# Kernel tuning notes

Hardware: AMD Instinct MI355X
Metric: run time of the kernel (lower is better)

Reference implementation:

```python
"""Two consecutive layers of a hybrid bidirectional trunk for a latent diffusion /
flow-matching generator with an un-noised context prefix.

Inputs:
  x      (BATCH, SEQ, D_MODEL)      noisy latent tokens (flattened grid, GRID_W columns)
  c      (BATCH, D_MODEL)           per-sample conditioning vector
  ctx    (BATCH, CTX_LEN, D_MODEL)  context tokens (plain sequence, no positions)
  c_ctx  (D_MODEL,)                 learned modulation vector used for context tokens
  all per-layer parameters are stacked on a leading DEPTH axis
Output:
  (BATCH, SEQ, D_MODEL) latent stream after DEPTH layers.

Each layer: half-step SwiGLU -> parallel gated token mixing (differential attention,
bidirectional Mamba-2 SSD, bidirectional S5) -> half-step SwiGLU. Every sub-layer is
adaLN-modulated (shift/scale/gate) and followed by a DeepNorm post-LayerNorm.
"""
import math
import jax
import jax.numpy as jnp
from jax import lax
import numpy as np

D_MODEL = 2048
BATCH = 4
SEQ = 4096
DEPTH = 2

GRID_W = 64
CTX_LEN = 256

DN_ALPHA = (2 * DEPTH) ** 0.25
DN_BETA = (8 * DEPTH) ** -0.25
N_SUB = 3
N_MOD = 3 * N_SUB
FFN_HALF = 0.5
D_FF = 5632
LN_EPS = 1e-5
RMS_EPS = 1e-6

BRANCH_W = D_MODEL // 2
N_BRANCH = 3

ATT_DH = 64
ATT_DV = 2 * ATT_DH
ATT_HEADS = BRANCH_W // ATT_DV
ATT_QK_W = ATT_HEADS * 2 * ATT_DH
ATT_BLOCK = 128
ROPE_BASE = 10000.0
ROPE_FREQS = ATT_DH // 4
LAMBDA_INIT_BASE = 0.8
LAMBDA_INIT_SPAN = 0.6
LAMBDA_INIT_RATE = 0.3

SSD_P = 64
SSD_HEADS = BRANCH_W // SSD_P
SSD_GROUPS = 4
SSD_HPG = SSD_HEADS // SSD_GROUPS
SSD_N = 128
SSD_CONV = 5
SSD_CHUNK = 128
SSD_INNER = SSD_HEADS * SSD_P
SSD_BC_W = SSD_GROUPS * SSD_N
SSD_XBC_W = SSD_INNER + 2 * SSD_BC_W
SSD_NORM_GROUP = SSD_INNER // SSD_GROUPS

S5_CH = BRANCH_W
S5_GROUP_CH = 16
S5_GROUPS = S5_CH // S5_GROUP_CH
S5_N = 64

IN_SPLITS = (ATT_QK_W, ATT_QK_W, ATT_HEADS * ATT_DV, SSD_INNER, SSD_XBC_W,
             2 * SSD_HEADS, S5_CH, N_BRANCH * D_MODEL)
IN_COLS = sum(IN_SPLITS)


def split_cols(t, sizes):
    cuts = [int(v) for v in np.cumsum(sizes)[:-1]]
    return jnp.split(t, cuts, axis=-1)


def flip_time(t, direction):
    return jnp.flip(t, axis=1) if direction else t


def layer_norm(t, g, b):
    tf = t.astype(jnp.float32)
    mu = jnp.mean(tf, axis=-1, keepdims=True)
    var = jnp.mean(jnp.square(tf - mu), axis=-1, keepdims=True)
    return ((tf - mu) * lax.rsqrt(var + LN_EPS) * g + b).astype(t.dtype)


def rms_norm(t, w):
    tf = t.astype(jnp.float32)
    return (tf * lax.rsqrt(jnp.mean(jnp.square(tf), axis=-1, keepdims=True) + RMS_EPS) * w).astype(t.dtype)


def swiglu(h, w1, w3, w2):
    return (jax.nn.silu(h @ w1) * (h @ w3)) @ w2


def adaln(m, j):
    return m[..., 3 * j, :], m[..., 3 * j + 1, :], m[..., 3 * j + 2, :]


def modulate(t, shift, scale):
    return t * (1.0 + scale) + shift


def post_norm(t, update, g, b):
    return layer_norm(DN_ALPHA * t + update, g, b)


def half_ffn(t, m, j, w1, w3, w2, g, b):
    shift, scale, gate = adaln(m, j)
    return post_norm(t, FFN_HALF * gate * swiglu(modulate(t, shift, scale), w1, w3, w2), g, b)


def axial_rope_tables(seq_len):
    rows = seq_len // GRID_W
    row = jnp.repeat(jnp.arange(rows), GRID_W)
    col = jnp.tile(jnp.arange(GRID_W), rows)
    inv = ROPE_BASE ** (-jnp.arange(ROPE_FREQS, dtype=jnp.float32) / ROPE_FREQS)
    ang = jnp.stack([row[:, None] * inv, col[:, None] * inv], axis=1)
    return jnp.cos(ang), jnp.sin(ang)


def apply_axial_rope(t, cos, sin):
    tr = t.astype(jnp.float32).reshape(*t.shape[:-1], 2, 2, ROPE_FREQS)
    t1, t2 = tr[..., 0, :], tr[..., 1, :]
    cs, sn = cos[:, None, None], sin[:, None, None]
    out = jnp.stack([t1 * cs - t2 * sn, t2 * cs + t1 * sn], axis=-2)
    return out.reshape(t.shape).astype(t.dtype)


def diff_attention(q, k, v, qc, kc, vc, lam_vec, subln_w, lam_init):
    bsz, seq = q.shape[:2]
    cos, sin = axial_rope_tables(seq)
    q = apply_axial_rope(q, cos, sin)
    k = apply_axial_rope(k, cos, sin)
    lv = lam_vec.astype(jnp.float32)
    lam = jnp.exp(jnp.sum(lv[0] * lv[1])) - jnp.exp(jnp.sum(lv[2] * lv[3])) + lam_init
    k_all = jnp.concatenate([kc, k], axis=1)
    v_all = jnp.concatenate([vc, v], axis=1)

    def attend(qb, kk, vv):
        s = jnp.einsum('bqhjd,bkhjd->bhjqk', qb, kk, preferred_element_type=jnp.float32) * (ATT_DH ** -0.5)
        p = jax.nn.softmax(s, axis=-1)
        a = p[:, :, 0] - lam * p[:, :, 1]
        return jnp.einsum('bhqk,bkhe->bqhe', a.astype(vv.dtype), vv)

    n_blk = seq // ATT_BLOCK
    q_blocks = q.reshape(bsz, n_blk, ATT_BLOCK, ATT_HEADS, 2, ATT_DH).swapaxes(0, 1)
    o = lax.map(lambda qb: attend(qb, k_all, v_all), q_blocks)
    o = o.swapaxes(0, 1).reshape(bsz, seq, ATT_HEADS, ATT_DV)
    oc = attend(qc, kc, vc)

    def heads_out(t):
        return (rms_norm(t, subln_w) * (1.0 - lam_init)).reshape(*t.shape[:2], ATT_HEADS * ATT_DV)

    return heads_out(o), heads_out(oc)


def dwconv_centred(u, w, b):
    out = lax.conv_general_dilated(
        u, w[:, None, :].astype(u.dtype), window_strides=(1,),
        padding=((SSD_CONV // 2, SSD_CONV // 2),),
        dimension_numbers=('NWC', 'WIO', 'NWC'), feature_group_count=u.shape[-1])
    return out + b.astype(u.dtype)


def ssd_chunked(xs, dt, a, bm, cm, h0):
    """xs (B,T,G,E,P), dt (B,T,G,E) f32, a (G,E), bm/cm (B,T,G,N), h0 (B,G,E,P,N).
    h_t = exp(dt_t a) h_{t-1} + dt_t B_t x_t ;  y_t = C_t h_t.  Returns y (B,T,G,E,P), h_T."""
    bsz, T, G, E, P = xs.shape
    N = bm.shape[-1]
    L = SSD_CHUNK
    nc = T // L
    f32 = jnp.float32
    xdt = (xs.astype(f32) * dt[..., None]).reshape(bsz, nc, L, G, E, P)
    bc = bm.astype(f32).reshape(bsz, nc, L, G, N)
    cc = cm.astype(f32).reshape(bsz, nc, L, G, N)
    da = (dt * a).reshape(bsz, nc, L, G, E).transpose(0, 1, 3, 4, 2)
    da_cs = jnp.cumsum(da, axis=-1)
    seg = da_cs[..., :, None] - da_cs[..., None, :]
    lower = jnp.tril(jnp.ones((L, L), dtype=bool))
    decay = jnp.where(lower, jnp.exp(jnp.where(lower, seg, 0.0)), 0.0)
    cb = jnp.einsum('bclgn,bcsgn->bcgls', cc, bc)
    y_diag = jnp.einsum('bcgels,bcsgep->bclgep', cb[:, :, :, None] * decay, xdt)
    to_end = jnp.exp(da_cs[..., -1:] - da_cs).transpose(0, 1, 4, 2, 3)
    states = jnp.einsum('bclgn,bclgep->bcgepn', bc, xdt * to_end[..., None])
    chunk_decay = jnp.exp(da_cs[..., -1])

    def carry_step(h, inp):
        dec, st = inp
        return h * dec[..., None, None] + st, h

    h_last, h_prev = lax.scan(carry_step, h0.astype(f32),
                              (chunk_decay.swapaxes(0, 1), states.swapaxes(0, 1)))
    h_prev = h_prev.swapaxes(0, 1)
    from_start = jnp.exp(da_cs).transpose(0, 1, 4, 2, 3)[..., None]
    y_off = jnp.einsum('bclgn,bcgepn->bclgep', cc, h_prev) * from_start
    return (y_diag + y_off).reshape(bsz, T, G, E, P), h_last


def mamba2_mixer(z, xbc, dt, zc, xbcc, dtc, conv_w, conv_b, a_log, dt_bias, d_skip, norm_w):
    f32 = jnp.float32
    a = -jnp.exp(a_log.astype(f32)).reshape(2, SSD_GROUPS, SSD_HPG)
    dsk = d_skip.astype(f32).reshape(SSD_GROUPS, SSD_HPG, 1)

    def prep(xbc_t, dt_t):
        bsz, T = xbc_t.shape[:2]
        xbc_t = jax.nn.silu(dwconv_centred(xbc_t, conv_w, conv_b))
        xs, bm, cm = split_cols(xbc_t, (SSD_INNER, SSD_BC_W, SSD_BC_W))
        xs = xs.reshape(bsz, T, SSD_GROUPS, SSD_HPG, SSD_P)
        bm = bm.reshape(bsz, T, SSD_GROUPS, SSD_N)
        cm = cm.reshape(bsz, T, SSD_GROUPS, SSD_N)
        dts = jax.nn.softplus(dt_t.astype(f32).reshape(bsz, T, 2, SSD_GROUPS, SSD_HPG)
                              + dt_bias.astype(f32).reshape(2, SSD_GROUPS, SSD_HPG))
        return xs, bm, cm, dts

    xs, bm, cm, dts = prep(xbc, dt)
    xsc, bmc, cmc, dtsc = prep(xbcc, dtc)
    y = xs.astype(f32) * dsk
    yc = xsc.astype(f32) * dsk
    h0 = jnp.zeros((xs.shape[0], SSD_GROUPS, SSD_HPG, SSD_P, SSD_N), f32)
    for direction in range(2):
        fl = lambda t: flip_time(t, direction)
        y_c, h_c = ssd_chunked(fl(xsc), fl(dtsc[:, :, direction]), a[direction], fl(bmc), fl(cmc), h0)
        y_l, _ = ssd_chunked(fl(xs), fl(dts[:, :, direction]), a[direction], fl(bm), fl(cm), h_c)
        yc = yc + fl(y_c)
        y = y + fl(y_l)

    def gate_norm(y_t, z_t):
        bsz, T = z_t.shape[:2]
        gated = y_t.reshape(bsz, T, SSD_INNER) * jax.nn.silu(z_t.astype(f32))
        normed = rms_norm(gated.reshape(bsz, T, SSD_GROUPS, SSD_NORM_GROUP),
                          norm_w.reshape(SSD_GROUPS, SSD_NORM_GROUP))
        return normed.reshape(bsz, T, SSD_INNER).astype(z_t.dtype)

    return gate_norm(y, z), gate_norm(yc, zc)


def complex_affine_combine(e1, e2):
    a1r, a1i, b1r, b1i = e1
    a2r, a2i, b2r, b2i = e2
    return (a1r * a2r - a1i * a2i, a1r * a2i + a1i * a2r,
            a2r * b1r - a2i * b1i + b2r, a2r * b1i + a2i * b1r + b2i)


def s5_scan(u, lam_re, lam_im, log_step, b_re, b_im, c_re, c_im, h0_re, h0_im):
    """u (B,T,G,16) f32; lam (G,N); log_step (G,); b (G,N,16); c (G,16,N); h0 (B,G,N).
    Returns Re(C h_t) (B,T,G,16) and the final complex state."""
    T = u.shape[1]
    step = jnp.exp(log_step)[:, None]
    mag = jnp.exp(lam_re * step)
    ang = lam_im * step
    ab_re, ab_im = mag * jnp.cos(ang), mag * jnp.sin(ang)
    den = lam_re * lam_re + lam_im * lam_im
    k_re = ((ab_re - 1.0) * lam_re + ab_im * lam_im) / den
    k_im = (ab_im * lam_re - (ab_re - 1.0) * lam_im) / den
    bb_re = k_re[..., None] * b_re - k_im[..., None] * b_im
    bb_im = k_re[..., None] * b_im + k_im[..., None] * b_re
    bu_re = jnp.einsum('btgh,gnh->btgn', u, bb_re)
    bu_im = jnp.einsum('btgh,gnh->btgn', u, bb_im)
    a_re = jnp.broadcast_to(ab_re, (1, T) + ab_re.shape)
    a_im = jnp.broadcast_to(ab_im, (1, T) + ab_im.shape)
    p_re, p_im, h_re, h_im = lax.associative_scan(
        complex_affine_combine, (a_re, a_im, bu_re, bu_im), axis=1)
    h_re, h_im = (h_re + p_re * h0_re[:, None] - p_im * h0_im[:, None],
                  h_im + p_re * h0_im[:, None] + p_im * h0_re[:, None])
    y = jnp.einsum('btgn,ghn->btgh', h_re, c_re) - jnp.einsum('btgn,ghn->btgh', h_im, c_im)
    return y, h_re[:, -1], h_im[:, -1]


def s5_mixer(u, uc, lam_re, lam_im, log_step, b_re, b_im, c_re, c_im, d_skip, glu_w, glu_b):
    f32 = jnp.float32
    grp = lambda t: t.astype(f32).reshape(*t.shape[:2], S5_GROUPS, S5_GROUP_CH)
    ug, ucg = grp(u), grp(uc)
    dsk = d_skip.astype(f32).reshape(S5_GROUPS, S5_GROUP_CH)
    y, yc = ug * dsk, ucg * dsk
    zeros = jnp.zeros((u.shape[0], S5_GROUPS, S5_N), f32)
    for direction in range(2):
        fl = lambda t: flip_time(t, direction)
        prm = [t[direction].astype(f32) for t in (lam_re, lam_im, log_step, b_re, b_im, c_re, c_im)]
        y_c, hc_re, hc_im = s5_scan(fl(ucg), *prm, zeros, zeros)
        y_l, _, _ = s5_scan(fl(ug), *prm, hc_re, hc_im)
        yc = yc + fl(y_c)
        y = y + fl(y_l)

    def glu(t):
        t = jax.nn.gelu(t.reshape(*t.shape[:2], S5_CH))
        return (t * jax.nn.sigmoid(t @ glu_w + glu_b)).astype(u.dtype)

    return glu(y), glu(yc)


def token_mixer(h, hc, w_in, att_lam, att_subln, lam_init, conv_w, conv_b, a_log, dt_bias,
                ssd_d, ssd_norm, lam_re, lam_im, log_step, b_re, b_im, c_re, c_im,
                s5_d, glu_w, glu_b, w_branch, w_out):
    q, k, v, z, xbc, dt, u, g = split_cols(h @ w_in, IN_SPLITS)
    qc, kc, vc, zc, xbcc, dtc, uc, gc = split_cols(hc @ w_in, IN_SPLITS)
    qk_heads = lambda t: t.reshape(*t.shape[:2], ATT_HEADS, 2, ATT_DH)
    v_heads = lambda t: t.reshape(*t.shape[:2], ATT_HEADS, ATT_DV)
    o_att, oc_att = diff_attention(qk_heads(q), qk_heads(k), v_heads(v),
                                   qk_heads(qc), qk_heads(kc), v_heads(vc),
                                   att_lam, att_subln, lam_init)
    o_ssd, oc_ssd = mamba2_mixer(z, xbc, dt, zc, xbcc, dtc, conv_w, conv_b, a_log, dt_bias, ssd_d, ssd_norm)
    o_s5, oc_s5 = s5_mixer(u, uc, lam_re, lam_im, log_step, b_re, b_im, c_re, c_im, s5_d, glu_w, glu_b)

    def merge(branches, gate_logits):
        br = jnp.stack([t.astype(gate_logits.dtype) for t in branches], axis=-2)
        gates = jax.nn.sigmoid(gate_logits.reshape(*gate_logits.shape[:-1], N_BRANCH, D_MODEL))
        mixed = jnp.sum(gates * jnp.einsum('btjc,jcd->btjd', br, w_branch), axis=-2)
        return mixed @ w_out

    return merge((o_att, o_ssd, o_s5), g), merge((oc_att, oc_ssd, oc_s5), gc)


def setup_inputs(seed: int = 0) -> dict:
    key = jax.random.key(seed)
    keys = jax.random.split(key, 40)
    kit = iter(range(40))
    f32 = jnp.float32
    L, D = DEPTH, D_MODEL

    def nrm(shape, scale):
        return jax.random.normal(keys[next(kit)], shape, f32) * scale

    def unif(shape, lo, hi):
        return jax.random.uniform(keys[next(kit)], shape, f32, lo, hi)

    x = nrm((BATCH, SEQ, D), 1.0)
    c = nrm((BATCH, D), 1.0)
    ctx = nrm((BATCH, CTX_LEN, D), 1.0)
    c_ctx = nrm((D,), 1.0)
    w_mod = nrm((L, D, N_MOD * D), D ** -0.5)
    b_mod = nrm((L, N_MOD * D), 0.01)
    ln_g = 1.0 + nrm((L, N_SUB, D), 0.02)
    ln_b = nrm((L, N_SUB, D), 0.02)
    ffn_w1 = nrm((L, 2, D, D_FF), D ** -0.5)
    ffn_w3 = nrm((L, 2, D, D_FF), D ** -0.5)
    ffn_w2 = nrm((L, 2, D_FF, D), DN_BETA * D_FF ** -0.5)
    w_in = nrm((L, D, IN_COLS), D ** -0.5)
    att_lam = nrm((L, 4, ATT_DH), 0.1)
    att_subln = 1.0 + nrm((L, ATT_DV), 0.02)
    ssd_conv_w = nrm((L, SSD_CONV, SSD_XBC_W), SSD_CONV ** -0.5)
    ssd_conv_b = nrm((L, SSD_XBC_W), 0.01)
    ssd_a_log = jnp.log(unif((L, 2, SSD_HEADS), 1.0, 16.0))
    dt0 = jnp.exp(unif((L, 2, SSD_HEADS), math.log(1e-3), math.log(1e-1)))
    ssd_dt_bias = dt0 + jnp.log(-jnp.expm1(-dt0))
    ssd_d = 1.0 + nrm((L, SSD_HEADS), 0.02)
    ssd_norm = 1.0 + nrm((L, SSD_INNER), 0.02)
    s5_lam_re = -0.5 * jnp.exp(nrm((L, 2, S5_GROUPS, S5_N), 0.02))
    s5_lam_im = math.pi * jnp.arange(S5_N, dtype=f32) + nrm((L, 2, S5_GROUPS, S5_N), 0.01)
    s5_log_step = unif((L, 2, S5_GROUPS), math.log(1e-3), math.log(1e-1))
    s5_b_re = nrm((L, 2, S5_GROUPS, S5_N, S5_GROUP_CH), (2 * S5_GROUP_CH) ** -0.5)
    s5_b_im = nrm((L, 2, S5_GROUPS, S5_N, S5_GROUP_CH), (2 * S5_GROUP_CH) ** -0.5)
    s5_c_re = nrm((L, 2, S5_GROUPS, S5_GROUP_CH, S5_N), S5_N ** -0.5)
    s5_c_im = nrm((L, 2, S5_GROUPS, S5_GROUP_CH, S5_N), S5_N ** -0.5)
    s5_d = nrm((L, S5_CH), 1.0)
    s5_glu_w = nrm((L, S5_CH, S5_CH), S5_CH ** -0.5)
    s5_glu_b = nrm((L, S5_CH), 0.01)
    w_branch = nrm((L, N_BRANCH, BRANCH_W, D), DN_BETA * BRANCH_W ** -0.5)
    w_out = nrm((L, D, D), DN_BETA * D ** -0.5)
    return {"x": x, "c": c, "ctx": ctx, "c_ctx": c_ctx, "w_mod": w_mod, "b_mod": b_mod,
            "ln_g": ln_g, "ln_b": ln_b, "ffn_w1": ffn_w1, "ffn_w3": ffn_w3, "ffn_w2": ffn_w2,
            "w_in": w_in, "att_lam": att_lam, "att_subln": att_subln,
            "ssd_conv_w": ssd_conv_w, "ssd_conv_b": ssd_conv_b, "ssd_a_log": ssd_a_log,
            "ssd_dt_bias": ssd_dt_bias, "ssd_d": ssd_d, "ssd_norm": ssd_norm,
            "s5_lam_re": s5_lam_re, "s5_lam_im": s5_lam_im, "s5_log_step": s5_log_step,
            "s5_b_re": s5_b_re, "s5_b_im": s5_b_im, "s5_c_re": s5_c_re, "s5_c_im": s5_c_im,
            "s5_d": s5_d, "s5_glu_w": s5_glu_w, "s5_glu_b": s5_glu_b,
            "w_branch": w_branch, "w_out": w_out}


def reference(x, c, ctx, c_ctx, w_mod, b_mod, ln_g, ln_b, ffn_w1, ffn_w3, ffn_w2, w_in,
              att_lam, att_subln, ssd_conv_w, ssd_conv_b, ssd_a_log, ssd_dt_bias, ssd_d, ssd_norm,
              s5_lam_re, s5_lam_im, s5_log_step, s5_b_re, s5_b_im, s5_c_re, s5_c_im,
              s5_d, s5_glu_w, s5_glu_b, w_branch, w_out):
    h, hc = x, ctx
    for i in range(DEPTH):
        mod = (jax.nn.silu(c) @ w_mod[i] + b_mod[i]).reshape(c.shape[0], 1, N_MOD, D_MODEL)
        mod_c = (jax.nn.silu(c_ctx) @ w_mod[i] + b_mod[i]).reshape(N_MOD, D_MODEL)
        lam_init = LAMBDA_INIT_BASE - LAMBDA_INIT_SPAN * math.exp(-LAMBDA_INIT_RATE * i)
        h = half_ffn(h, mod, 0, ffn_w1[i, 0], ffn_w3[i, 0], ffn_w2[i, 0], ln_g[i, 0], ln_b[i, 0])
        hc = half_ffn(hc, mod_c, 0, ffn_w1[i, 0], ffn_w3[i, 0], ffn_w2[i, 0], ln_g[i, 0], ln_b[i, 0])
        sh, sc, gt = adaln(mod, 1)
        shc, scc, gtc = adaln(mod_c, 1)
        y, yc = token_mixer(modulate(h, sh, sc), modulate(hc, shc, scc), w_in[i],
                            att_lam[i], att_subln[i], lam_init,
                            ssd_conv_w[i], ssd_conv_b[i], ssd_a_log[i], ssd_dt_bias[i], ssd_d[i], ssd_norm[i],
                            s5_lam_re[i], s5_lam_im[i], s5_log_step[i], s5_b_re[i], s5_b_im[i],
                            s5_c_re[i], s5_c_im[i], s5_d[i], s5_glu_w[i], s5_glu_b[i],
                            w_branch[i], w_out[i])
        h = post_norm(h, gt * y, ln_g[i, 1], ln_b[i, 1])
        h = half_ffn(h, mod, 2, ffn_w1[i, 1], ffn_w3[i, 1], ffn_w2[i, 1], ln_g[i, 2], ln_b[i, 2])
        if i + 1 < DEPTH:
            hc = post_norm(hc, gtc * yc, ln_g[i, 1], ln_b[i, 1])
            hc = half_ffn(hc, mod_c, 2, ffn_w1[i, 1], ffn_w3[i, 1], ffn_w2[i, 1], ln_g[i, 2], ln_b[i, 2])
    return h
```

## Files before the change

### kernel.hip

```cpp
#include <hip/hip_runtime.h>
#include <hip/hip_bf16.h>
#include <cstdio>
#include <cstdint>
#include <cmath>

#ifndef MK_PER_PHASE
#define MK_PER_PHASE 0
#endif

#define LAS __attribute__((address_space(3)))
#define GAS __attribute__((address_space(1)))
typedef unsigned short bf16_t;
typedef short bf16x8 __attribute__((ext_vector_type(8)));
typedef float f32x4 __attribute__((ext_vector_type(4)));
typedef float f32x2 __attribute__((ext_vector_type(2)));
typedef float f32x16 __attribute__((ext_vector_type(16)));
typedef unsigned u32x4 __attribute__((ext_vector_type(4)));
typedef unsigned u32x2 __attribute__((ext_vector_type(2)));
typedef short s16x4 __attribute__((ext_vector_type(4)));

constexpr int NB = 4, SEQ = 4096, CTX = 256, RB = SEQ + CTX  , R = NB * RB  , NPAN = R / 256  , PPB = RB / 256  ;
constexpr int D = 2048, DFF = 5632, N13 = 2 * DFF, NMOD = 9 * D  ;
constexpr int LDP = 13312;
constexpr int NIN = 13568;
constexpr int PQ = 0, PK = 1024, PV = 2048, PZ = 3072, PX = 4096, PU = 6144, PG = 7168;
constexpr float DN_ALPHA = 1.41421356237309515f;
constexpr float LN_EPS = 1e-5f, RMS_EPS = 1e-6f;
constexpr float QSCALE = 0.125f * 1.4426950408889634f;

constexpr size_t MiB = 1u << 20;
constexpr size_t WS_CTL = 0, CTL_ZERO_BYTES = 1 * MiB;
constexpr size_t WS_MOD = 1 * MiB;
constexpr size_t WS_ROPE = 2 * MiB;
constexpr size_t WS_STATS = 2 * MiB + 65536;
constexpr size_t WS_IDENT = 2 * MiB + 262144;
constexpr size_t WS_MODP = 3 * MiB;
constexpr size_t WS_DT = 15 * MiB;
constexpr size_t WS_H = 18 * MiB;
constexpr size_t WS_HC = WS_H + 68 * MiB;
constexpr size_t WS_HM = 154 * MiB;
constexpr size_t WS_PROJ = 222 * MiB;
constexpr size_t WS_O = 664 * MiB;
constexpr size_t WS_YD = 732 * MiB;
constexpr size_t WS_YS = 800 * MiB;
constexpr size_t WS_W = 868 * MiB;
constexpr size_t W_13 = 0, W_2 = 88 * MiB, W_IN = 132 * MiB, W_B = 185 * MiB, W_O = 197 * MiB, W_GLU = 205 * MiB;
constexpr size_t WS_S5ST = 1075 * MiB;
constexpr size_t WS_S5H = 1143 * MiB;
constexpr size_t WS_S5M = 1183 * MiB;
constexpr size_t WS_S5A = 1207 * MiB;
constexpr size_t WS_GQ0 = WS_O + 34 * MiB, WS_GQ1 = WS_YS + 34 * MiB, WS_GQ2 = 1208 * MiB;
constexpr size_t WS_END = 1242 * MiB;
__device__ __forceinline__ size_t gq_off(int j) { return j == 0 ? WS_GQ0 : (j == 1 ? WS_GQ1 : WS_GQ2); }
constexpr int S5M = 1088;
constexpr int CW_BAR = 4096;

__device__ __forceinline__ unsigned cvt_pk_bf16(float lo, float hi) { unsigned r; asm volatile("v_cvt_pk_bf16_f32 %0, %1, %2" : "=v"(r) : "v"(lo), "v"(hi)); return r; }
__device__ __forceinline__ float bflo(unsigned u) { return __uint_as_float(u << 16); }
__device__ __forceinline__ float bfhi(unsigned u) { return __uint_as_float(u & 0xffff0000u); }
__device__ __forceinline__ float bf1(bf16_t h) { return __uint_as_float((unsigned)h << 16); }
typedef _Float16 h16x2 __attribute__((ext_vector_type(2)));
typedef _Float16 h16x4 __attribute__((ext_vector_type(4)));
__device__ __forceinline__ f32x4 ld_h4(const _Float16* p) { const h16x4 h = *(const h16x4*)p; return (f32x4){(float)h[0], (float)h[1], (float)h[2], (float)h[3]}; }
__device__ __forceinline__ void st_h4(_Float16* p, f32x4 v) { h16x4 h; h[0] = (_Float16)v[0]; h[1] = (_Float16)v[1]; h[2] = (_Float16)v[2]; h[3] = (_Float16)v[3]; *(h16x4*)p = h; }
__device__ __forceinline__ float sigmoidf_(float x) { return __builtin_amdgcn_rcpf(1.0f + __builtin_amdgcn_exp2f(-1.4426950408889634f * x)); }
__device__ __forceinline__ float siluf_(float x) { return x * sigmoidf_(x); }
__device__ __forceinline__ int lane_now() { int l; asm volatile("v_mbcnt_lo_u32_b32 %0, -1, 0\n\tv_mbcnt_hi_u32_b32 %0, -1, %0" : "=v"(l)); return l; }
__device__ __forceinline__ float shx(float v, int m, int lane) { return __int_as_float(__builtin_amdgcn_ds_bpermute((lane ^ m) << 2, __float_as_int(v))); }
__device__ __forceinline__ float wave_sum(float v, int lane) {
#pragma unroll
    for (int o = 1; o < 64; o <<= 1) v += shx(v, o, lane);
    return v;
}
#define LDS_WAIT() asm volatile("s_waitcnt lgkmcnt(0)" ::: "memory")
#define VM_WAIT() asm volatile("s_waitcnt vmcnt(0)" ::: "memory")

namespace pg8 {
constexpr int BM = 256, BK = 64, HALF = 128, HTB = HALF * BK * 2, STAGE_BYTES = 8 * HTB, NXCD = 8, WGM = 8, PPB_ = 17;
__host__ __device__ __forceinline__ int lds_byte(int r, int c) { const int st = (r >> 4) * 2 + (c >> 5), rr = r & 15, cc = c & 31, ob = rr * 64 + cc * 2; return st * 1024 + (ob ^ (((ob >> 9) & 1) << 5)); }
__host__ __device__ __forceinline__ void stage_rc(int b, int& R_, int& C_) { const int st = b / 1024, sb = b % 1024, swz = sb ^ (((sb >> 9) & 1) << 5); R_ = (st >> 1) * 16 + swz / 64; C_ = (st & 1) * 32 + (swz % 64) / 2; }

struct Unit { int pm, pn, aux, kt; const char* a; const char* b; };
struct Gemm { int lda, ldb, K; };

__device__ __forceinline__ void xcd_remap(int L, int nM, int nN, int& pm, int& pn) {
    const int nwg = nM * nN; int wgid = L;
    { const int q = nwg / NXCD, r = nwg % NXCD, xcd = wgid % NXCD, off = wgid / NXCD; wgid = (xcd < r ? xcd * (q + 1) : r * (q + 1) + (xcd - r) * q) + off; }
    const int nig = WGM * nN, gid = wgid / nig, fm = gid * WGM, gsz = (nM - fm) < WGM ? (nM - fm) : WGM;
    pm = fm + ((wgid % nig) % gsz); pn = (wgid % nig) / gsz;
}
struct StaticOrder {
    int nM, nN, nwg, G, c, kt, latonly, nctx; const char* A; const char* B; size_t tA, tB;
    __device__ __forceinline__ void init(int nM_, int nN_, int G_, int c_, const void* A_, int lda, const void* B_, int ldb, int K, int latonly_ = 0, int nctx_ = 0) { nM = nM_; nN = nN_; nwg = nM * nN; G = G_; c = c_; kt = K / BK; latonly = latonly_; nctx = nctx_;
        A = (const char*)A_; B = (const char*)B_; tA = (size_t)BM * lda * 2; tB = (size_t)BM * ldb * 2; }
    __device__ __forceinline__ bool next(int i, Unit& u) const {
        const long L = (long)i * G + c;
        if (L < nwg) { xcd_remap((int)L, nM, nN, u.pm, u.pn); if (latonly) u.pm += (u.pm >> 4) + 1; u.aux = 0; u.kt = kt; u.a = A + (size_t)u.pm * tA; u.b = B + (size_t)u.pn * tB; return true; }
        const int x = (int)(L - nwg); if (x >= nctx) return false;
        const int q = x & 3, t2 = x >> 2; u.pm = PPB_ * (t2 / nN); u.pn = t2 % nN; u.aux = 1; u.kt = kt >> 2;
        u.a = A + (size_t)u.pm * tA + (size_t)q * (kt >> 2) * BK * 2; u.b = B + (size_t)u.pn * tB + (size_t)q * (kt >> 2) * BK * 2; return true;
    }
};
template <class Epi, class Sched, int AMODE = 0, bool HOOK = false>
__device__ __forceinline__ void gemm_phase(LAS unsigned char* lds, const Gemm g, const Sched& S, const Epi& E, const int tid) {
    const int wid = __builtin_amdgcn_readfirstlane(tid >> 6), lane = tid & 63, wr = wid >> 2, wc = wid & 3, fr = lane & 15, fq = lane >> 4;
    unsigned voffA[2], voffB[2];
#pragma unroll
    for (int i = 0; i < 2; ++i) { int R_, C_; stage_rc(tid * 16 + i * 8192, R_, C_);
        voffA[i] = (AMODE == 1) ? (unsigned)((R_ * 16 + (C_ >> 4)) * LDP + (C_ & 15)) * 2u : (unsigned)(R_ * g.lda + C_) * 2u; voffB[i] = (unsigned)(R_ * g.ldb + C_) * 2u; }
    const size_t kstep = (size_t)(BK * 2), kstepA = (AMODE == 1) ? (size_t)(4 * LDP * 2) : kstep;
    const size_t hstepA = (AMODE == 1) ? (size_t)HALF * 16 * LDP * 2 : (size_t)HALF * g.lda * 2, hstepB = (size_t)HALF * g.ldb * 2;
    const unsigned ldsw = (unsigned)wid * 1024u;
    const int aoff = lds_byte(wr * 64 + fr, fq * 8), boff = lds_byte(wc * 32 + fr, fq * 8);
#define PG8_SA(b, h) (((b) * 2 + (h)) * HTB)
#define PG8_SB(b, h) ((4 + (b) * 2 + (h)) * HTB)
#define PG8_STAGE(bufoff, gbase, voff) do { _Pragma("unroll") for (int _i = 0; _i < 2; ++_i) \
        __builtin_amdgcn_global_load_lds((const unsigned*)((const char*)(gbase) + (voff)[_i]), (LAS unsigned*)(lds + (bufoff) + ldsw + _i * 8192), 16, 0, 0); } while (0)
#define PG8_LDA(dst, b, h) do { _Pragma("unroll") for (int m = 0; m < 4; ++m) _Pragma("unroll") for (int k = 0; k < 2; ++k) dst[m][k] = *(const LAS bf16x8*)(lds + PG8_SA(b, h) + aoff + m * 2048 + k * 1024); } while (0)
#define PG8_LDB(dst, b, h) do { _Pragma("unroll") for (int n = 0; n < 2; ++n) _Pragma("unroll") for (int k = 0; k < 2; ++k) dst[n][k] = *(const LAS bf16x8*)(lds + PG8_SB(b, h) + boff + n * 2048 + k * 1024); } while (0)
#define PG8_MMA(ai, bj, At, Bt) do { __builtin_amdgcn_s_setprio(1); _Pragma("unroll") for (int m = 0; m < 4; ++m) _Pragma("unroll") for (int n = 0; n < 2; ++n) _Pragma("unroll") for (int k = 0; k < 2; ++k) \
        acc[ai][bj][m][n] = __builtin_amdgcn_mfma_f32_16x16x32_bf16(Bt[n][k], At[m][k], acc[ai][bj][m][n], 0, 0, 0); __builtin_amdgcn_s_setprio(0); } while (0)
#define PG8_WAIT_V(n) asm volatile("s_waitcnt vmcnt(" #n ")" ::: "memory")
#define PG8_WAIT_L(n) asm volatile("s_waitcnt lgkmcnt(" #n ")" ::: "memory")
#define PG8_BAR __builtin_amdgcn_s_barrier()
#define PG8_SCHED __builtin_amdgcn_sched_barrier(0)
    Unit cur, nxt; int ui = 0;
    if (!S.next(0, cur)) return;
    f32x4 acc[2][2][4][2];
#pragma unroll
    for (int a = 0; a < 2; ++a)
#pragma unroll
        for (int b = 0; b < 2; ++b)
#pragma unroll
            for (int m = 0; m < 4; ++m)
#pragma unroll
                for (int n = 0; n < 2; ++n) acc[a][b][m][n] = (f32x4){0.f, 0.f, 0.f, 0.f};
    bf16x8 At[4][2], B0[2][2], B1[2][2];
    const char* cA = cur.a; const char* cB = cur.b;
    PG8_STAGE(PG8_SB(0, 0), cB, voffB); PG8_STAGE(PG8_SB(0, 1), cB + hstepB, voffB); PG8_STAGE(PG8_SA(0, 0), cA, voffA); PG8_STAGE(PG8_SA(0, 1), cA + hstepA, voffA);
    if (wr == 1) PG8_BAR;
    PG8_WAIT_V(2); PG8_BAR;
    PG8_STAGE(PG8_SB(1, 0), cB + kstep, voffB); PG8_STAGE(PG8_SA(1, 0), cA + kstepA, voffA); PG8_STAGE(PG8_SB(1, 1), cB + hstepB + kstep, voffB);
    PG8_WAIT_V(6); PG8_BAR;
    for (;;) {
        const bool has_next = S.next(ui + 1, nxt);
        const char* nA = has_next ? nxt.a : cA; const char* nB = has_next ? nxt.b : cB;
        const int nt = cur.kt;
        for (int t = 0; t < nt; t += 2) {
            const bool last = (t == nt - 2);
            if constexpr (HOOK) { if (t == 16 || t == 32) E.mid(acc, cur, t >> 4, wr, wc); }
            const char* a1 = cA + (size_t)(t + 1) * kstepA;
            const char* a2 = last ? nA : cA + (size_t)(t + 2) * kstepA; const char* b2 = last ? nB : cB + (size_t)(t + 2) * kstep;
            const char* a3 = a2 + kstepA; const char* b3 = b2 + kstep;
            PG8_LDB(B0, 0, 0); PG8_LDB(B1, 0, 1); PG8_SCHED; PG8_LDA(At, 0, 0); PG8_STAGE(PG8_SA(1, 1), a1 + hstepA, voffA);
            PG8_WAIT_V(8); PG8_WAIT_L(0); PG8_BAR; PG8_MMA(0, 0, At, B0); PG8_MMA(0, 1, At, B1); PG8_BAR; PG8_SCHED;
            PG8_LDA(At, 0, 1); PG8_STAGE(PG8_SB(0, 0), b2, voffB); PG8_STAGE(PG8_SB(0, 1), b2 + hstepB, voffB); PG8_STAGE(PG8_SA(0, 0), a2, voffA);
            PG8_WAIT_V(8); PG8_WAIT_L(0); PG8_BAR; PG8_MMA(1, 0, At, B0); PG8_MMA(1, 1, At, B1); PG8_BAR; PG8_SCHED;
            PG8_LDB(B0, 1, 0); PG8_LDB(B1, 1, 1); PG8_SCHED; PG8_LDA(At, 1, 0); PG8_STAGE(PG8_SA(0, 1), a2 + hstepA, voffA);
            PG8_WAIT_V(8); PG8_WAIT_L(0); PG8_BAR; PG8_MMA(0, 0, At, B0); PG8_MMA(0, 1, At, B1); PG8_BAR; PG8_SCHED;
            PG8_LDA(At, 1, 1); PG8_STAGE(PG8_SB(1, 0), b3, voffB); PG8_STAGE(PG8_SB(1, 1), b3 + hstepB, voffB); PG8_STAGE(PG8_SA(1, 0), a3, voffA);
            PG8_WAIT_V(8); PG8_WAIT_L(0); PG8_BAR; PG8_MMA(1, 0, At, B0); PG8_MMA(1, 1, At, B1); PG8_BAR; PG8_SCHED;
        }
        if (wr == 0) PG8_BAR;
        E(acc, cur, wr, wc, fr, fq);
        if (!has_next) break;
#pragma unroll
        for (int a = 0; a < 2; ++a)
#pragma unroll
            for (int b = 0; b < 2; ++b)
#pragma unroll
                for (int m = 0; m < 4; ++m)
#pragma unroll
                    for (int n = 0; n < 2; ++n) acc[a][b][m][n] = (f32x4){0.f, 0.f, 0.f, 0.f};
        cur = nxt; cA = nA; cB = nB; ++ui;
        if (wr == 1) PG8_BAR;
    }
    PG8_WAIT_V(0);
    PG8_BAR;
#undef PG8_SA
#undef PG8_SB
#undef PG8_STAGE
#undef PG8_LDA
#undef PG8_LDB
#undef PG8_MMA
#undef PG8_WAIT_V
#undef PG8_WAIT_L
#undef PG8_BAR
#undef PG8_SCHED
}
}

struct EpiSwiGLU {
    bf16_t* O;
    __device__ __forceinline__ void operator()(const f32x4 (&acc)[2][2][4][2], const pg8::Unit& u, int wr, int wc, int, int) const { const int ln_ = lane_now(); const int fr = ln_ & 15, fq = ln_ >> 4;
        const int row0 = u.pm * 256 + wr * 64 + fr, hc0 = u.pn * 128 + wc * 16 + 4 * fq;
#pragma unroll
        for (int ai = 0; ai < 2; ++ai)
#pragma unroll
            for (int m = 0; m < 4; ++m) { bf16_t* rowp = O + (size_t)(row0 + ai * 128 + m * 16) * DFF + hc0;
#pragma unroll
                for (int bj = 0; bj < 2; ++bj) { const f32x4 a = acc[ai][bj][m][0], b = acc[ai][bj][m][1];
                    u32x2 w; w.x = cvt_pk_bf16(siluf_(a[0]) * b[0], siluf_(a[1]) * b[1]); w.y = cvt_pk_bf16(siluf_(a[2]) * b[2], siluf_(a[3]) * b[3]);
                    *(u32x2*)(rowp + bj * 64) = w; } }
    }
};
struct EpiResid {
    _Float16* H; float* HC; const float* gate; const float* lng; const float* lnb; const float* stats;
    __device__ __forceinline__ void operator()(const f32x4 (&acc)[2][2][4][2], const pg8::Unit& u, int wr, int wc, int, int) const { const int ln_ = lane_now(); const int fr = ln_ & 15, fq = ln_ >> 4;
        const int pp = u.pm % PPB, mi = (pp == 0) ? 4 : (u.pm / PPB);
        const int rl0 = wr * 64 + fr, col0 = u.pn * 256 + wc * 32 + 4 * fq;
        if (u.aux) {
            float* hc = HC + (size_t)(u.pm / PPB) * 256 * D;
#pragma unroll
            for (int bj = 0; bj < 2; ++bj)
#pragma unroll
                for (int n = 0; n < 2; ++n) { const f32x4 gv = *(const f32x4*)(gate + (size_t)mi * NMOD + col0 + bj * 128 + n * 16);
#pragma unroll
                    for (int ai = 0; ai < 2; ++ai)
#pragma unroll
                        for (int m = 0; m < 4; ++m) { float* p = hc + (size_t)(rl0 + ai * 128 + m * 16) * D + col0 + bj * 128 + n * 16; const f32x4 v = gv * acc[ai][bj][m][n];
                            unsafeAtomicAdd(p, v[0]); unsafeAtomicAdd(p + 1, v[1]); unsafeAtomicAdd(p + 2, v[2]); unsafeAtomicAdd(p + 3, v[3]); } }
            return;
        }
        f32x2 st[2][4];
#pragma unroll
        for (int ai = 0; ai < 2; ++ai)
#pragma unroll
            for (int m = 0; m < 4; ++m) st[ai][m] = *(const f32x2*)(stats + (size_t)(u.pm * 256 + rl0 + ai * 128 + m * 16) * 2);
#pragma unroll
        for (int bj = 0; bj < 2; ++bj) {
            h16x4 tv[2][2][4];
#pragma unroll
            for (int n = 0; n < 2; ++n)
#pragma unroll
                for (int ai = 0; ai < 2; ++ai)
#pragma unroll
                    for (int m = 0; m < 4; ++m) tv[n][ai][m] = *(const h16x4*)(H + (size_t)(u.pm * 256 + rl0 + ai * 128 + m * 16) * D + col0 + bj * 128 + n * 16);
#pragma unroll
            for (int n = 0; n < 2; ++n) { const int c = col0 + bj * 128 + n * 16; const f32x4 gv = *(const f32x4*)(gate + (size_t)mi * NMOD + c);
                const f32x4 g4 = *(const f32x4*)(lng + c) * DN_ALPHA, b4 = *(const f32x4*)(lnb + c) * DN_ALPHA;
#pragma unroll
                for (int ai = 0; ai < 2; ++ai)
#pragma unroll
                    for (int m = 0; m < 4; ++m) { const h16x4 h = tv[n][ai][m]; const f32x4 t = (f32x4){(float)h[0], (float)h[1], (float)h[2], (float)h[3]};
                        st_h4(H + (size_t)(u.pm * 256 + rl0 + ai * 128 + m * 16) * D + c, (t - st[ai][m].x) * st[ai][m].y * g4 + b4 + gv * acc[ai][bj][m][n]); } }
            asm volatile("" ::: "memory"); }
    }
};
struct EpiProj {
    bf16_t* P; float* DT; const float* rc; const float* rs; bf16_t* U2;
    __device__ __forceinline__ void operator()(const f32x4 (&acc)[2][2][4][2], const pg8::Unit& u, int wr, int wc, int, int) const { const int ln_ = lane_now(); const int fr = ln_ & 15, fq = ln_ >> 4;
        const int pp = u.pm % PPB; const int row0 = u.pm * 256 + wr * 64 + fr;
        const int pn = u.pn;
        if (pn == 52) {
            if (wc == 0) {
#pragma unroll
                for (int ai = 0; ai < 2; ++ai)
#pragma unroll
                    for (int m = 0; m < 4; ++m)
#pragma unroll
                        for (int n = 0; n < 2; ++n) *(f32x4*)(DT + (size_t)(row0 + ai * 128 + m * 16) * 32 + n * 16 + 4 * fq) = acc[ai][0][m][n];
            }
            return;
        }
        if (pn >= 28) {
            const int jg = (pn - 28) >> 3, pnd = (pn - 28) & 7;
            unsigned char* gq = (unsigned char*)P - WS_PROJ + gq_off(jg) + ((size_t)((u.pm * 8 + pnd) * 512 + (wr * 4 + wc) * 64 + ln_)) * 128;
#pragma unroll
            for (int ai = 0; ai < 2; ++ai)
#pragma unroll
                for (int m = 0; m < 4; ++m) { u32x4 w;
#pragma unroll
                    for (int bj = 0; bj < 2; ++bj)
#pragma unroll
                        for (int n = 0; n < 2; ++n) { const f32x4 v = acc[ai][bj][m][n]; unsigned q = 0;
#pragma unroll
                            for (int e = 0; e < 4; ++e) q |= (unsigned)fmaxf(__builtin_rintf(sigmoidf_(v[e]) * 255.0f), 1.0f) << (8 * e);
                            w[bj * 2 + n] = q; }
                    *(u32x4*)(gq + (ai * 4 + m) * 16) = w; }
            return;
        }
        const int col0 = pn * 256 + wc * 32 + 4 * fq;
        const int mode = (pn < 8) ? ((pp != 0) ? 1 : 0) : ((pn >= 12 && pn < 16) ? 2 : 0);
        const float sc = (pn < 4) ? QSCALE : 1.0f;
#pragma unroll
        for (int ai = 0; ai < 2; ++ai)
#pragma unroll
            for (int m = 0; m < 4; ++m) { const int rl = ai * 128 + wr * 64 + m * 16 + fr; bf16_t* rowp = P + (size_t)(u.pm * 256 + rl) * LDP + col0;
                f32x4 cs = (f32x4){1.f, 1.f, 1.f, 1.f}, sn = (f32x4){0.f, 0.f, 0.f, 0.f};
                if (mode == 1) { const int t = (pp - 1) * 256 + rl; const int pos = (wc & 1) ? (t & 63) : (t >> 6); cs = *(const f32x4*)(rc + pos * 16 + 4 * fq); sn = *(const f32x4*)(rs + pos * 16 + 4 * fq); }
#pragma unroll
                for (int bj = 0; bj < 2; ++bj) { f32x4 v0 = acc[ai][bj][m][0], v1 = acc[ai][bj][m][1];
                    if (mode == 1) { const f32x4 o0 = v0 * cs - v1 * sn, o1 = v1 * cs + v0 * sn; v0 = o0; v1 = o1; }
                    else if (mode == 2) {
#pragma unroll
                        for (int e = 0; e < 4; ++e) { v0[e] = siluf_(v0[e]); v1[e] = siluf_(v1[e]); } }
                    if (pn >= 24 && pn < 28) {
                        bf16_t* u2 = U2 + ((size_t)(((pn - 24) * 256 + bj * 128 + wc * 32) >> 4) * R + (size_t)(u.pm * 256 + rl)) * 16 + 4 * fq;
                        u32x2 a0, a1; a0.x = cvt_pk_bf16(v0[0], v0[1]); a0.y = cvt_pk_bf16(v0[2], v0[3]); a1.x = cvt_pk_bf16(v1[0], v1[1]); a1.y = cvt_pk_bf16(v1[2], v1[3]);
                        *(u32x2*)u2 = a0; *(u32x2*)(u2 + (size_t)R * 16) = a1; continue; }
                    v0 = v0 * sc; v1 = v1 * sc;
                    u32x2 w0, w1; w0.x = cvt_pk_bf16(v0[0], v0[1]); w0.y = cvt_pk_bf16(v0[2], v0[3]); w1.x = cvt_pk_bf16(v1[0], v1[1]); w1.y = cvt_pk_bf16(v1[2], v1[3]);
                    *(u32x2*)(rowp + bj * 128) = w0; *(u32x2*)(rowp + bj * 128 + 16) = w1; } }
    }
};
struct EpiGlu {
    bf16_t* P; const float* bias;
    __device__ __forceinline__ void operator()(const f32x4 (&acc)[2][2][4][2], const pg8::Unit& u, int wr, int wc, int, int) const { const int ln_ = lane_now(); const int fr = ln_ & 15, fq = ln_ >> 4;
        const int row0 = u.pm * 256 + wr * 64 + fr, col0 = u.pn * 256 + wc * 32 + 4 * fq;
#pragma unroll
        for (int ai = 0; ai < 2; ++ai)
#pragma unroll
            for (int m = 0; m < 4; ++m) { bf16_t* rowp = P + (size_t)(row0 + ai * 128 + m * 16) * LDP;
#pragma unroll
                for (int bj = 0; bj < 2; ++bj)
#pragma unroll
                    for (int n = 0; n < 2; ++n) { const int c = col0 + bj * 128 + n * 16; const f32x4 bv = *(const f32x4*)(bias + c); const u32x2 tv = *(const u32x2*)(rowp + PU + c);
                        const f32x4 a = acc[ai][bj][m][n] + bv; u32x2 w;
                        w.x = cvt_pk_bf16(bflo(tv.x) * sigmoidf_(a[0]), bfhi(tv.x) * sigmoidf_(a[1])); w.y = cvt_pk_bf16(bflo(tv.y) * sigmoidf_(a[2]), bfhi(tv.y) * sigmoidf_(a[3]));
                        *(u32x2*)(rowp + PK + c) = w; } }
    }
};
struct EpiMerge {
    const bf16_t* P; bf16_t* MIXB;
    static __device__ __forceinline__ int jmap(int seg) { return seg == 0 ? 0 : (seg == 1 ? 2 : 1); }
    __device__ __forceinline__ const unsigned char* gbase(const pg8::Unit& u, int seg, int wr, int wc, int ln_) const {
        return (const unsigned char*)P - WS_PROJ + gq_off(jmap(seg)) + ((size_t)((u.pm * 8 + u.pn) * 512 + (wr * 4 + wc) * 64 + ln_)) * 128; }
    __device__ __forceinline__ void mid(f32x4 (&acc)[2][2][4][2], const pg8::Unit& u, int seg, int wr, int wc) const {
        const int ln_ = lane_now(); const unsigned char* ga = gbase(u, seg - 1, wr, wc, ln_); const unsigned char* gb = gbase(u, seg, wr, wc, ln_);
        u32x4 a[2][4], b[2][4];
#pragma unroll
        for (int ai = 0; ai < 2; ++ai)
#pragma unroll
            for (int m = 0; m < 4; ++m) { a[ai][m] = *(const u32x4*)(ga + (ai * 4 + m) * 16); b[ai][m] = *(const u32x4*)(gb + (ai * 4 + m) * 16); }
        asm volatile("s_waitcnt vmcnt(0)" ::: "memory");
#pragma unroll
        for (int ai = 0; ai < 2; ++ai)
#pragma unroll
            for (int m = 0; m < 4; ++m)
#pragma unroll
                for (int bj = 0; bj < 2; ++bj)
#pragma unroll
                    for (int n = 0; n < 2; ++n) { const unsigned qa = a[ai][m][bj * 2 + n], qb = b[ai][m][bj * 2 + n]; f32x4 r;
#pragma unroll
                        for (int e = 0; e < 4; ++e) r[e] = (float)((qa >> (8 * e)) & 255u) * __builtin_amdgcn_rcpf((float)((qb >> (8 * e)) & 255u));
                        acc[ai][bj][m][n] = acc[ai][bj][m][n] * r; }
    }
    __device__ __forceinline__ void operator()(const f32x4 (&acc)[2][2][4][2], const pg8::Unit& u, int wr, int wc, int, int) const { const int ln_ = lane_now(); const int fr = ln_ & 15, fq = ln_ >> 4;
        const int row0 = u.pm * 256 + wr * 64 + fr, col0 = u.pn * 256 + wc * 32 + 4 * fq; const unsigned char* gl = gbase(u, 2, wr, wc, ln_);
#pragma unroll
        for (int ai = 0; ai < 2; ++ai)
#pragma unroll
            for (int m = 0; m < 4; ++m) { const size_t row = (size_t)(row0 + ai * 128 + m * 16); const u32x4 g4 = *(const u32x4*)(gl + (ai * 4 + m) * 16);
#pragma unroll
                for (int bj = 0; bj < 2; ++bj)
#pragma unroll
                    for (int n = 0; n < 2; ++n) { const int c = col0 + bj * 128 + n * 16; const unsigned gv = g4[bj * 2 + n];
                        f32x4 v = acc[ai][bj][m][n];
#pragma unroll
                        for (int e = 0; e < 4; ++e) v[e] *= (float)((gv >> (8 * e)) & 255u) * (1.0f / 255.0f);
                        u32x2 w; w.x = cvt_pk_bf16(v[0], v[1]); w.y = cvt_pk_bf16(v[2], v[3]); *(u32x2*)(MIXB + row * D + c) = w; } }
    }
};

struct S5AOrder {
    int G, c; const char* A; const char* B;
    __device__ __forceinline__ bool next(int i, pg8::Unit& u) const {
        const int idx = i * G + c; if (idx >= 640) return false;
        const int g = idx / 10, r = idx - 10 * g, nt = r / 5, mt = r - 5 * nt;
        u.pm = mt; u.pn = nt; u.aux = g; u.kt = 4; u.a = A + ((size_t)g * (R / 16) + (size_t)mt * 256) * 256 * 2; u.b = B + (size_t)(g * 512 + nt * 256) * 256 * 2; return true;
    }
};
struct EpiS5A {
    bf16_t* YL; bf16_t* ST;
    __device__ __forceinline__ void operator()(const f32x4 (&acc)[2][2][4][2], const pg8::Unit& u, int wr, int wc, int, int) const { const int ln_ = lane_now(); const int fr = ln_ & 15, fq = ln_ >> 4;
        const int g = u.aux;
#pragma unroll
        for (int ai = 0; ai < 2; ++ai)
#pragma unroll
            for (int m = 0; m < 4; ++m) { const int mr = u.pm * 256 + ai * 128 + wr * 64 + m * 16 + fr; if (mr < S5M) {
#pragma unroll
                for (int bj = 0; bj < 2; ++bj)
#pragma unroll
                    for (int n = 0; n < 2; ++n) { const f32x4 v = acc[ai][bj][m][n];
                        if (u.pn == 0) { const int rho = 8 * bj + 2 * wc + n; u32x2 w; w.x = cvt_pk_bf16(v[0], v[1]); w.y = cvt_pk_bf16(v[2], v[3]); *(u32x2*)(YL + (size_t)(16 * mr + rho) * 1024 + 16 * g + 4 * fq) = w; }
                        else { u32x2 w; w.x = cvt_pk_bf16(v[0], v[1]); w.y = cvt_pk_bf16(v[2], v[3]); *(u32x2*)(ST + ((size_t)g * S5M + mr) * 256 + bj * 128 + wc * 32 + n * 16 + 4 * fq) = w; } } } }
    }
};
struct S5COrder {
    int G, c; const char* A; const char* B;
    __device__ __forceinline__ bool next(int i, pg8::Unit& u) const {
        const int idx = i * G + c; if (idx >= 320) return false;
        const int g = idx / 5, mt = idx - 5 * g;
        u.pm = mt; u.pn = 0; u.aux = g; u.kt = 4; u.a = A + ((size_t)g * 1280 + mt * 256) * 256 * 2; u.b = B + (size_t)g * 256 * 256 * 2; return true;
    }
};
struct EpiS5C {
    const bf16_t* YL; bf16_t* P;
    __device__ __forceinline__ void operator()(const f32x4 (&acc)[2][2][4][2], const pg8::Unit& u, int wr, int wc, int, int) const { const int ln_ = lane_now(); const int fr = ln_ & 15, fq = ln_ >> 4;
        const int g = u.aux;
#pragma unroll
        for (int ai = 0; ai < 2; ++ai)
#pragma unroll
            for (int m = 0; m < 4; ++m) { const int mr = u.pm * 256 + ai * 128 + wr * 64 + m * 16 + fr; if (mr < S5M) {
#pragma unroll
                for (int bj = 0; bj < 2; ++bj)
#pragma unroll
                    for (int n = 0; n < 2; ++n) { const int rho = 8 * bj + 2 * wc + n; const size_t row = (size_t)(16 * mr + rho);
                        const u32x2 yl = *(const u32x2*)(YL + row * 1024 + 16 * g + 4 * fq); f32x4 v = acc[ai][bj][m][n];
                        v[0] += bflo(yl.x); v[1] += bfhi(yl.x); v[2] += bflo(yl.y); v[3] += bfhi(yl.y);
#pragma unroll
                        for (int e = 0; e < 4; ++e) { const float x = v[e]; const float inner = 0.7978845608028654f * (x + 0.044715f * x * x * x); const float th = 1.0f - 2.0f * __builtin_amdgcn_rcpf(1.0f + __builtin_amdgcn_exp2f(2.8853900817779268f * inner)); v[e] = 0.5f * x * (1.0f + th); }
                        u32x2 w; w.x = cvt_pk_bf16(v[0], v[1]); w.y = cvt_pk_bf16(v[2], v[3]); *(u32x2*)(P + row * LDP + PU + 16 * g + 4 * fq) = w; } } }
    }
};

namespace attn128 {
using bf16 = __hip_bfloat16;
constexpr int NW = 8, QBLK = 32, KVBLK = 64, LDQ = LDP, LDK = LDP, LDOB = LDP;
constexpr size_t SHM_V = KVBLK * 128 * 2, SHM_K = KVBLK * 64 * 2, SHM_ATTN = 2 * SHM_V + 2 * SHM_K + NW * 64 * 4, SHM_TOTAL = SHM_ATTN + NW * 8192;
constexpr float THRL = 11.5f;
#define A128_KSWZ(row, colB) ((row) * 128 + ((colB) ^ (((row) & 7) << 4)))
#define A128_SBAR() __builtin_amdgcn_sched_barrier(0)
__device__ __forceinline__ int crow(int r, int hi) { return (r & 3) + 8 * (r >> 2) + 4 * hi; }
__device__ __forceinline__ void partialSM(f32x16& p0, f32x16& p1, float& m_reg, float& mn, float& alpha) {
  float pmax = p0[0];
#pragma unroll
  for (int r = 1; r < 16; ++r) pmax = fmaxf(pmax, p0[r]);
#pragma unroll
  for (int r = 0; r < 16; ++r) pmax = fmaxf(pmax, p1[r]);
  { auto rr = __builtin_amdgcn_permlane32_swap(__float_as_uint(pmax), __float_as_uint(pmax), false, false); pmax = fmaxf(__uint_as_float(rr[0]), __uint_as_float(rr[1])); }
  if (__builtin_expect(__all(pmax - m_reg <= THRL), 1)) { mn = m_reg; alpha = 1.f; }
  else { mn = fmaxf(m_reg, pmax); alpha = __builtin_amdgcn_exp2f(m_reg - mn); m_reg = mn; }
#pragma unroll
  for (int r = 0; r < 16; ++r) { p0[r] = p0[r] - mn; p1[r] = p1[r] - mn; }
#pragma unroll
  for (int r = 0; r < 16; ++r) p0[r] = __builtin_amdgcn_exp2f(p0[r]);
}
__device__ __forceinline__ void finishSM(f32x16& p0, f32x16& p1, float alpha, float& l_reg, bf16x8& pa0, bf16x8& pa1, bf16x8& pa2, bf16x8& pa3) {
#pragma unroll
  for (int r = 0; r < 16; ++r) p1[r] = __builtin_amdgcn_exp2f(p1[r]);
  float ps = 0;
#pragma unroll
  for (int r = 0; r < 16; ++r) ps += p0[r];
#pragma unroll
  for (int r = 0; r < 16; ++r) ps += p1[r];
  { auto rr = __builtin_amdgcn_permlane32_swap(__float_as_uint(ps), __float_as_uint(ps), false, false); ps = __uint_as_float(rr[0]) + __uint_as_float(rr[1]); }
  l_reg = l_reg * alpha + ps;
#define A128_PK4(P, BASE, OUT) do { unsigned a0 = cvt_pk_bf16(P[BASE + 0], P[BASE + 1]), a1 = cvt_pk_bf16(P[BASE + 2], P[BASE + 3]);   \
    unsigned b0 = cvt_pk_bf16(P[BASE + 4], P[BASE + 5]), b1 = cvt_pk_bf16(P[BASE + 6], P[BASE + 7]);                              \
    auto r0 = __builtin_amdgcn_permlane32_swap(a0, b0, false, false); auto r1 = __builtin_amdgcn_permlane32_swap(a1, b1, false, false); \
    u32x4 w = {r0[0], r1[0], r0[1], r1[1]}; OUT = __builtin_bit_cast(bf16x8, w); } while (0)
  A128_PK4(p0, 0, pa0); A128_PK4(p0, 8, pa1); A128_PK4(p1, 0, pa2); A128_PK4(p1, 8, pa3);
#undef A128_PK4
}
__device__ __forceinline__ void qkt(f32x16& p0, f32x16& p1, const char* Ks, const bf16x8* qr, int r32, int hi) {
#pragma unroll
  for (int i = 0; i < 16; ++i) { p0[i] = 0.f; p1[i] = 0.f; }
#pragma unroll
  for (int d0 = 0; d0 < 4; ++d0) { const int cb = (d0 * 16 + hi * 8) * 2;
    const bf16x8 b0 = *reinterpret_cast<const bf16x8*>(Ks + A128_KSWZ(r32, cb));
    const bf16x8 b1 = *reinterpret_cast<const bf16x8*>(Ks + A128_KSWZ(32 + r32, cb));
    p0 = __builtin_amdgcn_mfma_f32_32x32x16_bf16(b0, qr[d0], p0, 0, 0, 0);
    p1 = __builtin_amdgcn_mfma_f32_32x32x16_bf16(b1, qr[d0], p1, 0, 0, 0); }
}
__device__ __forceinline__ int v_st(int k, int c) { const int kk = (k & ~0xC) | ((k & 4) << 1) | ((k & 8) >> 1); return ((kk >> 3) * 4 + (c >> 5)) * 512 + ((kk & 7) * 32 + (c & 31)) * 2; }
__device__ __forceinline__ int v_rd_base(int lane) { return ((lane & 3) << 3) | (((lane >> 2) & 3) << 6) | (((lane >> 4) & 1) << 5) | (((lane >> 5) & 1) << 8); }
constexpr int v_rd_off(int d0, int ks, int half) { return d0 * 512 + ks * 4096 + half * 2048; }
template <int OFF> __device__ __forceinline__ s16x4 tr_read(int vb) { s16x4 r; asm volatile("ds_read_b64_tr_b16 %0, %1 offset:%2" : "=&v"(r) : "v"(vb), "i"(OFF) : "memory"); return r; }
template <int D0> __device__ __forceinline__ void pv_one(f32x16& od, int vb, bf16x8 pa0, bf16x8 pa1, bf16x8 pa2, bf16x8 pa3) {
  const s16x4 l0 = tr_read<v_rd_off(D0, 0, 0)>(vb), h0 = tr_read<v_rd_off(D0, 0, 1)>(vb), l1 = tr_read<v_rd_off(D0, 1, 0)>(vb), h1 = tr_read<v_rd_off(D0, 1, 1)>(vb);
  const s16x4 l2 = tr_read<v_rd_off(D0, 2, 0)>(vb), h2 = tr_read<v_rd_off(D0, 2, 1)>(vb), l3 = tr_read<v_rd_off(D0, 3, 0)>(vb), h3 = tr_read<v_rd_off(D0, 3, 1)>(vb);
  asm volatile("s_waitcnt lgkmcnt(0)" ::: "memory"); A128_SBAR();
#define A128_PK(L, H) (bf16x8){L[0], L[1], L[2], L[3], H[0], H[1], H[2], H[3]}
  od = __builtin_amdgcn_mfma_f32_32x32x16_bf16(pa0, A128_PK(l0, h0), od, 0, 0, 0);
  od = __builtin_amdgcn_mfma_f32_32x32x16_bf16(pa1, A128_PK(l1, h1), od, 0, 0, 0);
  od = __builtin_amdgcn_mfma_f32_32x32x16_bf16(pa2, A128_PK(l2, h2), od, 0, 0, 0);
  od = __builtin_amdgcn_mfma_f32_32x32x16_bf16(pa3, A128_PK(l3, h3), od, 0, 0, 0);
#undef A128_PK
}
__device__ __forceinline__ void pv_d0(f32x16* o, int vb, bf16x8 pa0, bf16x8 pa1, bf16x8 pa2, bf16x8 pa3) {
  pv_one<0>(o[0], vb, pa0, pa1, pa2, pa3); pv_one<1>(o[1], vb, pa0, pa1, pa2, pa3); pv_one<2>(o[2], vb, pa0, pa1, pa2, pa3); pv_one<3>(o[3], vb, pa0, pa1, pa2, pa3);
}
__device__ __forceinline__ void unit(const bf16* __restrict__ Qb0, const bf16* __restrict__ Kh0, const bf16* __restrict__ Vh, bf16_t* Ob, int seq, char* lds, const int tid_in, const float lam, const float onem, const float* __restrict__ subw) {
#pragma unroll 1
 for (int mp = 0; mp < 2; ++mp) {
  int tid = tid_in; asm volatile("" : "+v"(tid));
  bf16_t* stage = (bf16_t*)(lds + SHM_ATTN) + (tid >> 6) * 4096;
  const bf16* Qb = Qb0 + mp * 64; const bf16* Kh = Kh0 + mp * 64;
  const int wid = __builtin_amdgcn_readfirstlane(tid >> 6), lane = tid & 63, r32 = lane & 31, hi = lane >> 5;
  char* V_lds = lds; char* K_lds = lds + 2 * SHM_V;
  float* ws = (float*)(lds + 2 * SHM_V + 2 * SHM_K) + wid * 64; float* li_l = ws; float* al_l = ws + 32;
  float m_reg = -1e30f, l_reg = 0; f32x16 o[4]; bf16x8 qr[4];
#pragma unroll
  for (int d = 0; d < 4; ++d)
#pragma unroll
    for (int r = 0; r < 16; ++r) o[d][r] = 0.f;
  const bf16* Qw = Qb + (long)(wid * QBLK + r32) * LDQ + hi * 8;
#pragma unroll
  for (int d0 = 0; d0 < 4; ++d0) qr[d0] = *reinterpret_cast<const bf16x8*>(Qw + d0 * 16);
  const int sr = tid >> 4, sc = (tid & 15) * 8, vst0 = v_st(sr, sc), vst1 = v_st(32 + sr, sc);
  const int kr = tid >> 3, kc = (tid & 7) * 8, kst = A128_KSWZ(kr, kc * 2);
  const int vb0 = (int)(uintptr_t)V_lds + v_rd_base(lane);
  struct { bf16x8 vs0, vs1, ks0; } sr_[2];
#define A128_SLOAD(i, k0) do { sr_[i].vs0 = *reinterpret_cast<const bf16x8*>(&Vh[(long)((k0) + sr) * LDK + sc]); sr_[i].vs1 = *reinterpret_cast<const bf16x8*>(&Vh[(long)((k0) + 32 + sr) * LDK + sc]); \
    sr_[i].ks0 = *reinterpret_cast<const bf16x8*>(&Kh[(long)((k0) + kr) * LDK + kc]); } while (0)
#define A128_SWRITE(b, i) do { *(bf16x8*)(V_lds + (b) * SHM_V + vst0) = sr_[i].vs0; *(bf16x8*)(V_lds + (b) * SHM_V + vst1) = sr_[i].vs1; *(bf16x8*)(K_lds + (b) * SHM_K + kst) = sr_[i].ks0; } while (0)
#define A128_SWAIT() asm volatile("s_waitcnt vmcnt(3)" ::: "memory")
#define A128_RESC(a) do { if (__any((a) < 1.f)) { if (hi == 0) al_l[r32] = (a); asm volatile("s_waitcnt lgkmcnt(0)" ::: "memory"); \
    _Pragma("unroll") for (int d = 0; d < 4; ++d) _Pragma("unroll") for (int r = 0; r < 16; ++r) o[d][r] *= al_l[crow(r, hi)]; } } while (0)
  f32x16 pA0, pA1, pB0, pB1; float mnA, mnB, alA, alB; bf16x8 pa0, pa1, pa2, pa3; const int NT = seq / KVBLK;
  A128_SLOAD(0, 0); asm volatile("s_waitcnt vmcnt(0)" ::: "memory"); A128_SWRITE(0, 0); __syncthreads();
  qkt(pA0, pA1, K_lds, qr, r32, hi); partialSM(pA0, pA1, m_reg, mnA, alA);
  A128_SLOAD(1, KVBLK); if (2 < NT) A128_SLOAD(0, 2 * KVBLK);
  A128_SWAIT(); A128_SWRITE(1, 1); __syncthreads();
  for (int j = 1; j + 1 < NT; j += 2) {
    A128_SBAR(); qkt(pB0, pB1, K_lds + SHM_K, qr, r32, hi);
    finishSM(pA0, pA1, alA, l_reg, pa0, pa1, pa2, pa3); A128_SBAR();
    A128_SLOAD(1, (j + 2) * KVBLK); A128_SBAR();
    pv_d0(o, vb0, pa0, pa1, pa2, pa3); partialSM(pB0, pB1, m_reg, mnB, alB);
    __syncthreads(); A128_SWAIT(); A128_SWRITE(0, 0);
    A128_RESC(alB); __syncthreads();
    A128_SBAR(); qkt(pA0, pA1, K_lds, qr, r32, hi);
    finishSM(pB0, pB1, alB, l_reg, pa0, pa1, pa2, pa3); A128_SBAR();
    if (j + 3 < NT) A128_SLOAD(0, (j + 3) * KVBLK); A128_SBAR();
    pv_d0(o, vb0 + (int)SHM_V, pa0, pa1, pa2, pa3); partialSM(pA0, pA1, m_reg, mnA, alA);
    __syncthreads(); A128_SWAIT(); A128_SWRITE(1, 1);
    A128_RESC(alA); __syncthreads();
  }
  A128_SBAR(); qkt(pB0, pB1, K_lds + SHM_K, qr, r32, hi);
  finishSM(pA0, pA1, alA, l_reg, pa0, pa1, pa2, pa3); A128_SBAR();
  pv_d0(o, vb0, pa0, pa1, pa2, pa3); partialSM(pB0, pB1, m_reg, mnB, alB);
  __syncthreads(); A128_RESC(alB);
  finishSM(pB0, pB1, alB, l_reg, pa0, pa1, pa2, pa3); A128_SBAR();
  pv_d0(o, vb0 + (int)SHM_V, pa0, pa1, pa2, pa3);
  if (hi == 0) li_l[r32] = l_reg; asm volatile("s_waitcnt lgkmcnt(0)" ::: "memory");
  float rli[16];
#pragma unroll
  for (int r = 0; r < 16; ++r) rli[r] = __builtin_amdgcn_rcpf(li_l[crow(r, hi)]);
  if (mp == 0) {
#pragma unroll
    for (int r = 0; r < 16; ++r)
#pragma unroll
      for (int d0 = 0; d0 < 4; ++d0) stage[(r * 4 + d0) * 64 + lane] = (bf16_t)(cvt_pk_bf16(o[d0][r] * rli[r], 0.f) & 0xffffu);
  } else {
    float ss[16];
#pragma unroll
    for (int r = 0; r < 16; ++r) { float q = 0.f;
#pragma unroll
      for (int d0 = 0; d0 < 4; ++d0) { const float a = bf1(stage[(r * 4 + d0) * 64 + lane]) - lam * bf1((bf16_t)(cvt_pk_bf16(o[d0][r] * rli[r], 0.f) & 0xffffu)); o[d0][r] = a; q += a * a; }
      ss[r] = q; }
#pragma unroll
    for (int m = 1; m < 32; m <<= 1)
#pragma unroll
      for (int r = 0; r < 16; ++r) ss[r] += __int_as_float(__builtin_amdgcn_ds_bpermute((lane ^ m) << 2, __float_as_int(ss[r])));
    float sw[4];
#pragma unroll
    for (int d0 = 0; d0 < 4; ++d0) sw[d0] = subw[d0 * 32 + r32] * onem;
    bf16_t* Ow = Ob + (long)(wid * QBLK) * LDOB;
#pragma unroll
    for (int r = 0; r < 16; ++r) { const int orow = crow(r, hi); const float rs = 1.0f / sqrtf(ss[r] * (1.f / 128.f) + RMS_EPS);
#pragma unroll
      for (int d0 = 0; d0 < 4; ++d0) Ow[(long)orow * LDOB + d0 * 32 + r32] = (bf16_t)(cvt_pk_bf16(o[d0][r] * rs * sw[d0], 0.f) & 0xffffu); }
  }
  __syncthreads();
 }
#undef A128_SLOAD
#undef A128_SWRITE
#undef A128_SWAIT
#undef A128_RESC
}
#undef A128_KSWZ
#undef A128_SBAR
}

#define XB_TMO      128
#define XB_XCNT(j)  (256  + 64 * (j))
#define XB_XSUB(j)  (1280 + 64 * (j))
#define XB_XGEN(j)  (2304 + 64 * (j))
#define XB_TOP      3328
#define XB_TOPGEN   3392
#define XCD_BAR_WORDS 3456
#define XB_SPIN_CAP (1u << 18)
__device__ __forceinline__ unsigned xb_ld(unsigned* p)              { return __hip_atomic_load(p, __ATOMIC_RELAXED, __HIP_MEMORY_SCOPE_AGENT); }
__device__ __forceinline__ unsigned xb_add(unsigned* p, unsigned v) { return __hip_atomic_fetch_add(p, v, __ATOMIC_RELAXED, __HIP_MEMORY_SCOPE_AGENT); }
__device__ __forceinline__ unsigned xb_xcc_id() { return (unsigned)__builtin_amdgcn_s_getreg((3 << 11) | 20) & 0xFu; }
#define XB_SPIN(cond, bar) do { unsigned _sp = 0; while (cond) { __builtin_amdgcn_s_sleep(1); \
    if ((++_sp & 255u) == 0u) { if (xb_ld(&(bar)[XB_TMO])) break; if (_sp > XB_SPIN_CAP) { atomicAdd(&(bar)[XB_TMO], 1u); break; } } } } while (0)
struct XcdBarrier { unsigned* bar; unsigned x; volatile LAS unsigned* st; };
__device__ __forceinline__ XcdBarrier xcd_barrier_post(unsigned* bar, volatile LAS unsigned* st) {
    XcdBarrier b; b.bar = bar; b.x = xb_xcc_id(); b.st = st;
    if (threadIdx.x == 0) (void)xb_add(&bar[XB_XCNT(b.x)], 1u);
    return b;
}
__device__ __forceinline__ void xcd_barrier_complete(unsigned* bar, unsigned x, unsigned& nloc, unsigned& nx) {
    const unsigned G = gridDim.x * gridDim.y * gridDim.z;
    unsigned sum, cnt, mine, sp = 0u;
    for (;;) {
        sum = 0u; cnt = 0u; mine = 0u;
#pragma unroll
        for (unsigned j = 0; j < 16; ++j) { const unsigned c = xb_ld(&bar[XB_XCNT(j)]); sum += c; cnt += (c > 0u) ? 1u : 0u; mine = (j == x) ? c : mine; }
        if (sum == G) break;
        __builtin_amdgcn_s_sleep(1);
        if ((++sp & 255u) == 0u) { if (xb_ld(&bar[XB_TMO])) break; if (sp > XB_SPIN_CAP) { atomicAdd(&bar[XB_TMO], 1u); break; } }
    }
    nloc = mine > 0u ? mine : 1u; nx = cnt > 0u ? cnt : 1u;
}
__device__ __forceinline__ void xcd_barrier(const XcdBarrier& b, const int tid) {
    asm volatile("s_waitcnt vmcnt(0)" ::: "memory");
    __syncthreads();
    if (tid == 0) {
        unsigned* bar = b.bar;
        __builtin_amdgcn_s_waitcnt(0);
        unsigned nloc = b.st[0], nx = b.st[1];
        if (nloc == 0u) { xcd_barrier_complete(bar, b.x, nloc, nx); b.st[0] = nloc; b.st[1] = nx; }
        const unsigned old = xb_add(&bar[XB_XSUB(b.x)], 1u);
        const unsigned gen = old / nloc;
        if (old + 1u == (gen + 1u) * nloc) {
            __builtin_amdgcn_fence(__ATOMIC_RELEASE, "agent");
            asm volatile("s_waitcnt vmcnt(0)" ::: "memory");
            const unsigned og = xb_add(&bar[XB_TOP], 1u);
            const unsigned tg = og / nx;
            if (og + 1u == (tg + 1u) * nx) xb_add(&bar[XB_TOPGEN], 1u);
            else XB_SPIN(xb_ld(&bar[XB_TOPGEN]) == tg, bar);
            __builtin_amdgcn_fence(__ATOMIC_ACQUIRE, "agent");
            xb_add(&bar[XB_XGEN(b.x)], 1u);
            asm volatile("s_waitcnt vmcnt(0)" ::: "memory");
        } else {
            XB_SPIN(xb_ld(&bar[XB_XGEN(b.x)]) == gen, bar);
            __builtin_amdgcn_fence(__ATOMIC_ACQUIRE, "agent");
            asm volatile("s_waitcnt vmcnt(0)" ::: "memory");
        }
    }
    __syncthreads();
}

constexpr int NWAVES = 8;
constexpr int RING_OFF = 0, RING_BYTES = 131072;
constexpr int LDSCTL_OFF = RING_BYTES, MISC_OFF = LDSCTL_OFF + 320;
constexpr int LDS_BYTES = 147456;
static_assert(attn128::SHM_TOTAL <= (size_t)RING_BYTES, "attention scratch fits the ring");

struct Args { const float* in[32]; float* out; unsigned char* ws; int ph_lo, ph_hi; };
constexpr int INTAB_OFF = LDSCTL_OFF + 1024;
__device__ __forceinline__ const float* inptr(LAS unsigned char* lds, int i) {
    const unsigned long long v = ((const LAS unsigned long long*)(lds + INTAB_OFF))[i];
    const unsigned lo = __builtin_amdgcn_readfirstlane((unsigned)v), hi = __builtin_amdgcn_readfirstlane((unsigned)(v >> 32));
    return (const float*)(GAS const float*)(((unsigned long long)hi << 32) | lo);
}
#define INP(i) inptr(F.lds, (i))
struct Frame {
    LAS unsigned char* lds; int tid, lane, wave, vcu, G, gw, NGW;
    unsigned char* ws;
};
enum { I_X = 0, I_C, I_CTX, I_CCTX, I_WMOD, I_BMOD, I_LNG, I_LNB, I_W1, I_W3, I_W2, I_WIN, I_ALAM, I_ASUB, I_CONVW, I_CONVB, I_ALOG, I_DTB, I_SSDD, I_SSDN,
       I_LRE, I_LIM, I_LSTEP, I_BRE, I_BIM, I_CRE, I_CIM, I_S5D, I_GLUW, I_GLUB, I_WBR, I_WOUT };

__device__ __forceinline__ void transpose_item64(const float* srcA, const float* srcB, int ldn, bool ffn, bf16_t* dst, int ldk, LAS bf16_t* scr  , int lane) {
    const int q = lane & 15, kr = lane >> 4; const bool isB = q >= 8; const int c = (q & 7) * 4; const float* src = isB ? srcB : srcA;
    f32x4 v[16];
#pragma unroll
    for (int i = 0; i < 16; ++i) v[i] = src ? *(const f32x4*)(src + (size_t)(4 * i + kr) * ldn + c) : (f32x4){0.f, 0.f, 0.f, 0.f};
    const int drow = ffn ? (32 * (c >> 4) + (c & 15) + (isB ? 16 : 0)) : (c + (isB ? 32 : 0));
#pragma unroll
    for (int i = 0; i < 16; ++i) { const int k = 4 * i + kr; const unsigned p01 = cvt_pk_bf16(v[i][0], v[i][1]), p23 = cvt_pk_bf16(v[i][2], v[i][3]);
        scr[(drow + 0) * 72 + k] = (bf16_t)(p01 & 0xffffu); scr[(drow + 1) * 72 + k] = (bf16_t)(p01 >> 16); scr[(drow + 2) * 72 + k] = (bf16_t)(p23 & 0xffffu); scr[(drow + 3) * 72 + k] = (bf16_t)(p23 >> 16); }
    LDS_WAIT(); asm volatile("" ::: "memory");
    const int c8 = lane & 7;
#pragma unroll
    for (int jj = 0; jj < 8; ++jj) { const int n = (lane >> 3) + 8 * jj; *(u32x4*)(dst + (size_t)n * ldk + 8 * c8) = *(const LAS u32x4*)(scr + n * 72 + 8 * c8); }
    LDS_WAIT(); asm volatile("" ::: "memory");
}
__device__ __forceinline__ void convert_layer_weights(const Args& A_, Frame& F, int l) {
    LAS bf16_t* scr = (LAS bf16_t*)(F.lds + RING_OFF + F.wave * 16384);
    unsigned char* W = F.ws + WS_W;
    constexpr int I13 = 32 * 176, I2 = 88 * 32, IIN = 32 * 212, IB = 16 * 32, IO = 32 * 32, IG = 16 * 16;
    constexpr int NIT = 2 * I13 + 2 * I2 + IIN + 3 * IB + IO + IG;
    for (int it = F.gw; it < NIT; it += F.NGW) {
        int r = it;
        if (r < 2 * I13) { const int f = r / I13; r -= f * I13; const int kb = r / 176, nb = r % 176;
            const float* w1 = INP(I_W1) + ((size_t)(l * 2 + f) * D + 64 * kb) * DFF + 32 * nb; const float* w3 = INP(I_W3) + ((size_t)(l * 2 + f) * D + 64 * kb) * DFF + 32 * nb;
            transpose_item64(w1, w3, DFF, true, (bf16_t*)(W + W_13) + ((size_t)f * N13 + 64 * nb) * D + 64 * kb, D, scr, F.lane); continue; }
        r -= 2 * I13;
        if (r < 2 * I2) { const int f = r / I2; r -= f * I2; const int kb = r / 32, nb = r % 32;
            const float* w2 = INP(I_W2) + ((size_t)(l * 2 + f) * DFF + 64 * kb) * D + 64 * nb;
            transpose_item64(w2, w2 + 32, D, false, (bf16_t*)(W + W_2) + ((size_t)f * D + 64 * nb) * DFF + 64 * kb, DFF, scr, F.lane); continue; }
        r -= 2 * I2;
        if (r < IIN) { const int kb = r / 212, nb = r % 212; const int n0 = 64 * nb; const float* wb = INP(I_WIN) + ((size_t)l * D + 64 * kb) * 13344;
            const float* sa = nullptr; const float* sb = nullptr;
            if (n0 < 6144) { sa = wb + n0; sb = sa + 32; } else if (n0 < 13312) { sa = wb + n0 + 32; sb = sa + 32; } else if (n0 == 13312) { sa = wb + 6144; }
            transpose_item64(sa, sb, 13344, false, (bf16_t*)(W + W_IN) + (size_t)n0 * D + 64 * kb, D, scr, F.lane); continue; }
        r -= IIN;
        if (r < 3 * IB) { const int jb = r / IB; r -= jb * IB; const int kb = r / 32, nb = r % 32;
            const float* w = INP(I_WBR) + ((size_t)(l * 3 + jb) * 1024 + 64 * kb) * D + 64 * nb;
            const int sp = (jb == 0) ? 0 : (jb == 1 ? 2 : 1); transpose_item64(w, w + 32, D, false, (bf16_t*)(W + W_B) + (size_t)(64 * nb) * 3072 + sp * 1024 + 64 * kb, 3072, scr, F.lane); continue; }
        r -= 3 * IB;
        if (r < IO) { const int kb = r / 32, nb = r % 32; const float* w = INP(I_WOUT) + ((size_t)l * D + 64 * kb) * D + 64 * nb;
            transpose_item64(w, w + 32, D, false, (bf16_t*)(W + W_O) + (size_t)(64 * nb) * D + 64 * kb, D, scr, F.lane); continue; }
        r -= IO;
        { const int kb = r / 16, nb = r % 16; const float* w = INP(I_GLUW) + ((size_t)l * 1024 + 64 * kb) * 1024 + 64 * nb;
            transpose_item64(w, w + 32, 1024, false, (bf16_t*)(W + W_GLU) + (size_t)(64 * nb) * 1024 + 64 * kb, 1024, scr, F.lane); }
    }
}
__device__ __forceinline__ void mod_partials(const Args& A_, Frame& F) {
    float* MODw = (float*)(F.ws + WS_MOD);
    for (int it = F.gw; it < 2 * 72 * 16; it += F.NGW) {
        const int l = it / (72 * 16), r = it % (72 * 16), ks = r / 72, cg = r % 72;
        const int col = cg * 256 + F.lane * 4; const float* w = INP(I_WMOD) + ((size_t)l * D + ks * 128) * NMOD + col;
        f32x4 a0 = {0.f, 0.f, 0.f, 0.f}, a1 = a0, a2 = a0, a3 = a0, a4 = a0;
        const float* c = INP(I_C) + ks * 128; const float* cc = INP(I_CCTX) + ks * 128;
#pragma unroll 16
        for (int k = 0; k < 128; ++k) { const f32x4 wv = *(const f32x4*)(w + (size_t)k * NMOD);
            a0 += wv * siluf_(c[k]); a1 += wv * siluf_(c[D + k]); a2 += wv * siluf_(c[2 * D + k]); a3 += wv * siluf_(c[3 * D + k]); a4 += wv * siluf_(cc[k]); }
        const int r9 = col / D; const float sc = (r9 == 2 || r9 == 8) ? 0.5f : 1.0f;
        if (ks == 0) { const f32x4 bv = *(const f32x4*)(INP(I_BMOD) + (size_t)l * NMOD + col); a0 += bv; a1 += bv; a2 += bv; a3 += bv; a4 += bv; }
        float* o = MODw + (size_t)l * 5 * NMOD + col;
#pragma unroll
        for (int e = 0; e < 4; ++e) { unsafeAtomicAdd(o + e, a0[e] * sc); unsafeAtomicAdd(o + NMOD + e, a1[e] * sc); unsafeAtomicAdd(o + 2 * NMOD + e, a2[e] * sc); unsafeAtomicAdd(o + 3 * NMOD + e, a3[e] * sc); unsafeAtomicAdd(o + 4 * NMOD + e, a4[e] * sc); }
    }
}
__device__ __forceinline__ void ln_pass(Frame& F, bool do_ln, const float* lng, const float* lnb, const float* modnext  , float* out, const float* xin = nullptr, const float* cin = nullptr) {
    _Float16* H = (_Float16*)(F.ws + WS_H); float* HC = (float*)(F.ws + WS_HC); bf16_t* HM = (bf16_t*)(F.ws + WS_HM); float* ST = (float*)(F.ws + WS_STATS);
    for (int row = F.gw; row < R; row += F.NGW) {
        const int b = row / RB, rr = row % RB; const bool isctx = rr < CTX; const int mi = isctx ? 4 : b;
        float* hc = HC + ((size_t)b * CTX + rr) * D; _Float16* hr = H + (size_t)row * D;
        f32x4 v[8]; float s = 0.f;
        if (xin) { const float* src = isctx ? cin + ((size_t)b * CTX + rr) * D : xin + ((size_t)b * SEQ + (rr - CTX)) * D;
#pragma unroll
            for (int i = 0; i < 8; ++i) v[i] = *(const f32x4*)(src + 256 * i + 4 * F.lane);
        } else if (isctx) {
#pragma unroll
            for (int i = 0; i < 8; ++i) v[i] = *(const f32x4*)(hc + 256 * i + 4 * F.lane);
        } else {
#pragma unroll
            for (int i = 0; i < 8; ++i) v[i] = ld_h4(hr + 256 * i + 4 * F.lane);
        }
#pragma unroll
        for (int i = 0; i < 8; ++i) s += (v[i][0] + v[i][1]) + (v[i][2] + v[i][3]);
        if (do_ln) {
            const float mean = wave_sum(s, F.lane) * (1.f / D); float s2 = 0.f;
#pragma unroll
            for (int i = 0; i < 8; ++i) { v[i] = v[i] - mean; s2 += (v[i][0] * v[i][0] + v[i][1] * v[i][1]) + (v[i][2] * v[i][2] + v[i][3] * v[i][3]); }
            const float rstd = 1.0f / sqrtf(wave_sum(s2, F.lane) * (1.f / D) + LN_EPS);
            if (!isctx && F.lane == 0) *(f32x2*)(ST + (size_t)row * 2) = (f32x2){mean, rstd};
#pragma unroll
            for (int i = 0; i < 8; ++i) { const f32x4 g = *(const f32x4*)(lng + 256 * i + 4 * F.lane), bb = *(const f32x4*)(lnb + 256 * i + 4 * F.lane); v[i] = v[i] * rstd * g + bb; if (isctx) *(f32x4*)(hc + 256 * i + 4 * F.lane) = v[i] * DN_ALPHA; }
        } else if (isctx) {
#pragma unroll
            for (int i = 0; i < 8; ++i) *(f32x4*)(hc + 256 * i + 4 * F.lane) = v[i] * DN_ALPHA;
        } else {
#pragma unroll
            for (int i = 0; i < 8; ++i) st_h4(hr + 256 * i + 4 * F.lane, v[i]);
            if (F.lane == 0) *(f32x2*)(ST + (size_t)row * 2) = (f32x2){0.f, 1.f};
        }
        if (modnext) {
            const float* sh = modnext + (size_t)mi * NMOD; const float* sc = sh + D;
#pragma unroll
            for (int i = 0; i < 8; ++i) { const f32x4 a = *(const f32x4*)(sh + 256 * i + 4 * F.lane), c = *(const f32x4*)(sc + 256 * i + 4 * F.lane); const f32x4 m = v[i] * (c + 1.0f) + a;
                u32x2 w; w.x = cvt_pk_bf16(m[0], m[1]); w.y = cvt_pk_bf16(m[2], m[3]); *(u32x2*)(HM + (size_t)row * D + 256 * i + 4 * F.lane) = w; }
        }
        if (out && !isctx) { float* orow = out + ((size_t)b * SEQ + (rr - CTX)) * D;
#pragma unroll
            for (int i = 0; i < 8; ++i) *(f32x4*)(orow + 256 * i + 4 * F.lane) = v[i]; }
    }
}

__device__ __forceinline__ void dt_tile(Frame& F, int l, int tile) {
    const bf16_t* A = (const bf16_t*)(F.ws + WS_HM) + (size_t)tile * 32 * D; const bf16_t* Bt = (const bf16_t*)(F.ws + WS_W + W_IN) + (size_t)13312 * D; float* DT = (float*)(F.ws + WS_DT);
    const int r = F.lane & 31, h = F.lane >> 5;
    f32x16 acc;
#pragma unroll
    for (int i = 0; i < 16; ++i) acc[i] = 0.f;
    const bf16_t* ap = A + (size_t)r * D + 8 * h; const bf16_t* bp = Bt + (size_t)r * D + 8 * h;
    for (int k0 = 0; k0 < 128; k0 += 16) {
        bf16x8 af[16], bfv[16];
#pragma unroll
        for (int e = 0; e < 16; ++e) { af[e] = *(const bf16x8*)(ap + 16 * (k0 + e)); bfv[e] = *(const bf16x8*)(bp + 16 * (k0 + e)); }
#pragma unroll
        for (int e = 0; e < 16; ++e) acc = __builtin_amdgcn_mfma_f32_32x32x16_bf16(af[e], bfv[e], acc, 0, 0, 0);
    }
    const float bias = INP(I_DTB)[l * 32 + r];
#pragma unroll
    for (int rg = 0; rg < 16; ++rg) { const int row = tile * 32 + (rg & 3) + 8 * (rg >> 2) + 4 * h; const float x = acc[rg] + bias; DT[(size_t)row * 32 + r] = fmaxf(x, 0.f) + log1pf(expf(-fabsf(x))); }
}
__device__ __forceinline__ void ssd_conv_pass(const Args& A_, Frame& F, int l) {
    const bf16_t* P = (const bf16_t*)(F.ws + WS_PROJ); bf16_t* XC = (bf16_t*)(F.ws + WS_HM);
    const float* cw = INP(I_CONVW) + (size_t)l * 5 * 2048; const float* cb = INP(I_CONVB) + (size_t)l * 2048;
    for (int it = F.gw; it < (R / 8) * 4; it += F.NGW) {
        const int r0 = (it >> 2) * 8, c0 = (it & 3) * 512 + F.lane * 8; const int rr0 = r0 % RB; const int lo = (rr0 < CTX) ? 0 : CTX, hi = (rr0 < CTX) ? CTX : RB;
        u32x4 x[12];
#pragma unroll
        for (int h = 0; h < 12; ++h) { const int r2 = rr0 + h - 2; x[h] = (r2 >= lo && r2 < hi) ? *(const u32x4*)(P + (size_t)(r0 + h - 2) * LDP + PX + c0) : (u32x4){0u, 0u, 0u, 0u}; }
        f32x4 w0[5], w1[5];
#pragma unroll
        for (int k = 0; k < 5; ++k) { w0[k] = *(const f32x4*)(cw + k * 2048 + c0); w1[k] = *(const f32x4*)(cw + k * 2048 + c0 + 4); }
        const f32x4 b0 = *(const f32x4*)(cb + c0), b1 = *(const f32x4*)(cb + c0 + 4);
#pragma unroll
        for (int jr = 0; jr < 8; ++jr) { f32x4 a0 = b0, a1 = b1;
#pragma unroll
            for (int k = 0; k < 5; ++k) { const u32x4 xv = x[jr + k];
                a0[0] += w0[k][0] * bflo(xv.x); a0[1] += w0[k][1] * bfhi(xv.x); a0[2] += w0[k][2] * bflo(xv.y); a0[3] += w0[k][3] * bfhi(xv.y);
                a1[0] += w1[k][0] * bflo(xv.z); a1[1] += w1[k][1] * bfhi(xv.z); a1[2] += w1[k][2] * bflo(xv.w); a1[3] += w1[k][3] * bfhi(xv.w); }
            u32x4 o; o.x = cvt_pk_bf16(siluf_(a0[0]), siluf_(a0[1])); o.y = cvt_pk_bf16(siluf_(a0[2]), siluf_(a0[3])); o.z = cvt_pk_bf16(siluf_(a1[0]), siluf_(a1[1])); o.w = cvt_pk_bf16(siluf_(a1[2]), siluf_(a1[3]));
            *(u32x4*)(XC + (size_t)(r0 + jr) * 2048 + c0) = o; }
    }
}
__device__ __forceinline__ int scan_row(int rb, int d, int step) { return d == 0 ? rb + step : (step < CTX ? rb + CTX - 1 - step : rb + (RB + CTX - 1) - step); }

__device__ __forceinline__ unsigned short bf16_1(float v) { return (unsigned short)(cvt_pk_bf16(v, 0.f) & 0xffffu); }
__device__ __forceinline__ void ssd_chain_fast(const Args& A_, Frame& F, int l, int cid) {
    constexpr int LS = 136;
    const int b = cid >> 6, d = (cid >> 5) & 1, hd = (cid >> 1) & 15, ph = cid & 1, g = hd >> 2; const int rb = b * RB;
    const bf16_t* XC = (const bf16_t*)(F.ws + WS_HM); const float* DT = (const float*)(F.ws + WS_DT); bf16_t* YD = (bf16_t*)(F.ws + WS_YD) + (size_t)d * R * 1024;
    const float a = -expf(INP(I_ALOG)[l * 32 + d * 16 + hd]);
    LAS bf16_t* Cs = (LAS bf16_t*)(F.lds); LAS bf16_t* Bs = Cs + 128 * LS; LAS bf16_t* Ms = Bs + 128 * LS; LAS bf16_t* XdT = Ms + 128 * LS; LAS bf16_t* Hb = XdT + 32 * LS;
    LAS float* csL = (LAS float*)(Hb + 32 * LS); LAS float* ecsL = csL + 128; LAS float* ewL = ecsL + 128; LAS float* misc = ewL + 128;
    const int tid = F.tid, lane = F.lane, w = F.wave, r = lane & 31, h = lane >> 5;
    f32x16 hacc;
#pragma unroll
    for (int i = 0; i < 16; ++i) hacc[i] = 0.f;
    for (int i = tid; i < 32 * LS / 2; i += 512) ((LAS unsigned*)Hb)[i] = 0u;
    u32x4 pc[4], pb[4], px; float pdt, pv0 = 0.f, pv1 = 0.f;
    const int rho0 = d ? 127 - lane : lane, rho1 = d ? 63 - lane : 64 + lane;
#define SSD_R0(k_) ((d == 0) ? rb + 128 * (k_) : ((k_) < 2 ? rb + 128 * (1 - (k_)) : rb + 256 + 128 * (33 - (k_))))
#define SSD_ISSUE(k_) do { const int r0n = SSD_R0(k_); \
        _Pragma("unroll") for (int i = 0; i < 4; ++i) { const int item = tid + 512 * i, row = item >> 4, seg = item & 15; const bf16_t* src = XC + (size_t)(r0n + row) * 2048 + g * 128 + seg * 8; pc[i] = *(const u32x4*)(src + 1536); pb[i] = *(const u32x4*)(src + 1024); } \
        { const int row = tid >> 2, seg = tid & 3; pdt = DT[(size_t)(r0n + row) * 32 + d * 16 + hd]; px = *(const u32x4*)(XC + (size_t)(r0n + row) * 2048 + hd * 64 + ph * 32 + seg * 8); } \
        if (w == 0) { pv0 = DT[(size_t)(r0n + rho0) * 32 + d * 16 + hd]; pv1 = DT[(size_t)(r0n + rho1) * 32 + d * 16 + hd]; } } while (0)
    SSD_ISSUE(0);
    for (int k = 0; k < 34; ++k) {
        const int r0 = SSD_R0(k);
        __syncthreads();
#pragma unroll
        for (int i = 0; i < 4; ++i) { const int item = tid + 512 * i, row = item >> 4, seg = item & 15; *(LAS u32x4*)(Cs + row * LS + seg * 8) = pc[i]; *(LAS u32x4*)(Bs + row * LS + seg * 8) = pb[i]; }
        { const int row = tid >> 2, seg = tid & 3; const float dtv = pdt; const u32x4 xv = px;
            LAS bf16_t* xo = XdT + (seg * 8) * LS + row;
            xo[0 * LS] = bf16_1(bflo(xv.x) * dtv); xo[1 * LS] = bf16_1(bfhi(xv.x) * dtv); xo[2 * LS] = bf16_1(bflo(xv.y) * dtv); xo[3 * LS] = bf16_1(bfhi(xv.y) * dtv);
            xo[4 * LS] = bf16_1(bflo(xv.z) * dtv); xo[5 * LS] = bf16_1(bfhi(xv.z) * dtv); xo[6 * LS] = bf16_1(bflo(xv.w) * dtv); xo[7 * LS] = bf16_1(bfhi(xv.w) * dtv); }
        if (w == 0) {
            float v0 = pv0 * a, v1 = pv1 * a;
#pragma unroll
            for (int o = 1; o < 64; o <<= 1) { const float t0 = __int_as_float(__builtin_amdgcn_ds_bpermute((lane - o) << 2, __float_as_int(v0))), t1 = __int_as_float(__builtin_amdgcn_ds_bpermute((lane - o) << 2, __float_as_int(v1))); if (lane >= o) { v0 += t0; v1 += t1; } }
            const float tot0 = __int_as_float(__builtin_amdgcn_ds_bpermute(63 << 2, __float_as_int(v0))); v1 += tot0;
            const float cend = __int_as_float(__builtin_amdgcn_ds_bpermute(63 << 2, __float_as_int(v1)));
            csL[rho0] = v0; csL[rho1] = v1; ecsL[rho0] = __builtin_amdgcn_exp2f(v0 * 1.4426950408889634f); ecsL[rho1] = __builtin_amdgcn_exp2f(v1 * 1.4426950408889634f);
            ewL[rho0] = __builtin_amdgcn_exp2f((cend - v0) * 1.4426950408889634f); ewL[rho1] = __builtin_amdgcn_exp2f((cend - v1) * 1.4426950408889634f);
            if (lane == 0) misc[0] = __builtin_amdgcn_exp2f(cend * 1.4426950408889634f);
        }
        if (k + 1 < 34) SSD_ISSUE(k + 1);
        __syncthreads();
        { const int lt = w >> 1;
#pragma unroll
          for (int q = 0; q < 2; ++q) { const int st = (w & 1) * 2 + q; const bool zero = (d == 0) ? (st > lt) : (st < lt);
            f32x16 acc;
#pragma unroll
            for (int i = 0; i < 16; ++i) acc[i] = 0.f;
            if (!zero) {
#pragma unroll
                for (int ks = 0; ks < 8; ++ks) { const bf16x8 af = *(const LAS bf16x8*)(Cs + (32 * lt + r) * LS + 16 * ks + 8 * h), bfv = *(const LAS bf16x8*)(Bs + (32 * st + r) * LS + 16 * ks + 8 * h);
                    acc = __builtin_amdgcn_mfma_f32_32x32x16_bf16(af, bfv, acc, 0, 0, 0); } }
            const int scol = 32 * st + r; const float css = csL[scol];
#pragma unroll
            for (int rg = 0; rg < 16; ++rg) { const int lrow = 32 * lt + (rg & 3) + 8 * (rg >> 2) + 4 * h; const bool valid = (d == 0) ? (scol <= lrow) : (scol >= lrow);
                const float v = valid ? acc[rg] * __builtin_amdgcn_exp2f((csL[lrow] - css) * 1.4426950408889634f) : 0.f; Ms[lrow * LS + scol] = bf16_1(v); } } }
        __syncthreads();
        if (w < 4) { const int lt = w;
            f32x16 acc;
#pragma unroll
            for (int i = 0; i < 16; ++i) acc[i] = 0.f;
#pragma unroll
            for (int ks = 0; ks < 8; ++ks) { const bf16x8 af = *(const LAS bf16x8*)(Cs + (32 * lt + r) * LS + 16 * ks + 8 * h), bfv = *(const LAS bf16x8*)(Hb + r * LS + 16 * ks + 8 * h);
                acc = __builtin_amdgcn_mfma_f32_32x32x16_bf16(af, bfv, acc, 0, 0, 0); }
#pragma unroll
            for (int rg = 0; rg < 16; ++rg) acc[rg] *= ecsL[32 * lt + (rg & 3) + 8 * (rg >> 2) + 4 * h];
#pragma unroll
            for (int ks = 0; ks < 8; ++ks) { const bool skip = (d == 0) ? (16 * ks >= 32 * (lt + 1)) : (16 * ks + 15 < 32 * lt);
                if (!skip) { const bf16x8 af = *(const LAS bf16x8*)(Ms + (32 * lt + r) * LS + 16 * ks + 8 * h), bfv = *(const LAS bf16x8*)(XdT + r * LS + 16 * ks + 8 * h);
                    acc = __builtin_amdgcn_mfma_f32_32x32x16_bf16(af, bfv, acc, 0, 0, 0); } }
            bf16_t* yo = YD + (size_t)(r0 + 32 * lt + 4 * h) * 1024 + hd * 64 + ph * 32 + r;
#pragma unroll
            for (int rg = 0; rg < 16; ++rg) yo[(size_t)((rg & 3) + 8 * (rg >> 2)) * 1024] = bf16_1(acc[rg]);
        } else { const int nt = w - 4; const float eend = misc[0];
#pragma unroll
            for (int i = 0; i < 16; ++i) hacc[i] *= eend;
#pragma unroll
            for (int ks = 0; ks < 8; ++ks) { const int k0 = 16 * ks + 8 * h; const u32x4 xa = *(const LAS u32x4*)(XdT + r * LS + k0); const f32x4 e0 = *(const LAS f32x4*)(ewL + k0), e1 = *(const LAS f32x4*)(ewL + k0 + 4);
                u32x4 aw; aw.x = cvt_pk_bf16(bflo(xa.x) * e0[0], bfhi(xa.x) * e0[1]); aw.y = cvt_pk_bf16(bflo(xa.y) * e0[2], bfhi(xa.y) * e0[3]); aw.z = cvt_pk_bf16(bflo(xa.z) * e1[0], bfhi(xa.z) * e1[1]); aw.w = cvt_pk_bf16(bflo(xa.w) * e1[2], bfhi(xa.w) * e1[3]);
                const LAS bf16_t* bp = Bs + k0 * LS + 32 * nt + r; u32x4 bw;
                bw.x = (unsigned)bp[0 * LS] | ((unsigned)bp[1 * LS] << 16); bw.y = (unsigned)bp[2 * LS] | ((unsigned)bp[3 * LS] << 16); bw.z = (unsigned)bp[4 * LS] | ((unsigned)bp[5 * LS] << 16); bw.w = (unsigned)bp[6 * LS] | ((unsigned)bp[7 * LS] << 16);
                hacc = __builtin_amdgcn_mfma_f32_32x32x16_bf16(__builtin_bit_cast(bf16x8, aw), __builtin_bit_cast(bf16x8, bw), hacc, 0, 0, 0); }
        }
        __syncthreads();
        if (w >= 4) { const int nt = w - 4;
#pragma unroll
            for (int rg = 0; rg < 16; ++rg) Hb[((rg & 3) + 8 * (rg >> 2) + 4 * h) * LS + 32 * nt + r] = bf16_1(hacc[rg]); }
    }
    __syncthreads();
#undef SSD_R0
#undef SSD_ISSUE
}
__device__ __forceinline__ void s5_setup(const Args& A_, Frame& F, int l) {
    LAS float* Pre = (LAS float*)(F.lds); LAS float* Pim = Pre + 2 * 17 * 64; LAS float* BBr = Pim + 2 * 17 * 64; LAS float* BBi = BBr + 2 * 64 * 16; LAS float* Kt = BBi + 2 * 64 * 16;
    bf16_t* Bt1 = (bf16_t*)(F.ws + WS_S5M); bf16_t* Bt2 = Bt1 + (size_t)64 * 512 * 256; float* A16 = (float*)(F.ws + WS_S5A);
    const int tid = F.tid;
    for (int g = blockIdx.x; g < 64; g += F.G) {
        if (tid < 128) { const int d = tid >> 6, n = tid & 63; const int pg_ = (l * 2 + d) * 64 + g;
            const float lre = INP(I_LRE)[pg_ * 64 + n], lim = INP(I_LIM)[pg_ * 64 + n], step = expf(INP(I_LSTEP)[pg_]);
            for (int dl = 0; dl <= 16; ++dl) { const float mag = expf(lre * step * (float)dl), ang = lim * step * (float)dl; Pre[(d * 17 + dl) * 64 + n] = mag * cosf(ang); Pim[(d * 17 + dl) * 64 + n] = mag * sinf(ang); }
            const float abr = Pre[(d * 17 + 1) * 64 + n], abi = Pim[(d * 17 + 1) * 64 + n];
            const float den = lre * lre + lim * lim; const float kre = ((abr - 1.f) * lre + abi * lim) / den, kim = (abi * lre - (abr - 1.f) * lim) / den;
            const float* br = INP(I_BRE) + ((size_t)pg_ * 64 + n) * 16; const float* bi = INP(I_BIM) + ((size_t)pg_ * 64 + n) * 16;
            for (int i = 0; i < 16; ++i) { const float x = br[i], y = bi[i]; BBr[(d * 64 + n) * 16 + i] = kre * x - kim * y; BBi[(d * 64 + n) * 16 + i] = kre * y + kim * x; }
            A16[((d * 64 + g) * 64 + n) * 2] = Pre[(d * 17 + 16) * 64 + n]; A16[((d * 64 + g) * 64 + n) * 2 + 1] = Pim[(d * 17 + 16) * 64 + n]; }
        __syncthreads();
        for (int q = 0; q < 16; ++q) { const int idx = tid + 512 * q; const int d = idx >> 12, dl = (idx >> 8) & 15, o = (idx >> 4) & 15, i = idx & 15; const int pg_ = (l * 2 + d) * 64 + g;
            const float* cr = INP(I_CRE) + ((size_t)pg_ * 16 + o) * 64; const float* ci = INP(I_CIM) + ((size_t)pg_ * 16 + o) * 64; float acc = 0.f;
            for (int n = 0; n < 64; ++n) { const float pr = Pre[(d * 17 + dl) * 64 + n], pi = Pim[(d * 17 + dl) * 64 + n], br = BBr[(d * 64 + n) * 16 + i], bi = BBi[(d * 64 + n) * 16 + i];
                acc += cr[n] * (pr * br - pi * bi) - ci[n] * (pr * bi + pi * br); }
            Kt[idx] = acc; }
        __syncthreads();
        for (int q = 0; q < 16; ++q) { const int item = tid + 512 * q; const int c1 = item >> 5, kb = (item & 31) * 8; const int rin = kb >> 4, i0 = kb & 15, rout = c1 >> 4, o = c1 & 15;
            float v[8];
#pragma unroll
            for (int e = 0; e < 8; ++e) { const int i = i0 + e; float x = 0.f; if (rout >= rin) x += Kt[((0 * 16 + (rout - rin)) * 16 + o) * 16 + i]; if (rin >= rout) x += Kt[((1 * 16 + (rin - rout)) * 16 + o) * 16 + i];
                if (rin == rout && i == o) x += INP(I_S5D)[l * 1024 + 16 * g + i]; v[e] = x; }
            u32x4 w; w.x = cvt_pk_bf16(v[0], v[1]); w.y = cvt_pk_bf16(v[2], v[3]); w.z = cvt_pk_bf16(v[4], v[5]); w.w = cvt_pk_bf16(v[6], v[7]);
            *(u32x4*)(Bt1 + ((size_t)g * 512 + c1) * 256 + kb) = w; }
        for (int q = 0; q < 16; ++q) { const int item = tid + 512 * q; const int c1 = item >> 5, kb = (item & 31) * 8; const int rin = kb >> 4, i0 = kb & 15; const int d = c1 >> 7, part = (c1 >> 6) & 1, n = c1 & 63;
            const int ex = (d == 0) ? 15 - rin : rin; const float pr = Pre[(d * 17 + ex) * 64 + n], pi = Pim[(d * 17 + ex) * 64 + n];
            float v[8];
#pragma unroll
            for (int e = 0; e < 8; ++e) { const float br = BBr[(d * 64 + n) * 16 + i0 + e], bi = BBi[(d * 64 + n) * 16 + i0 + e]; v[e] = part ? (pr * bi + pi * br) : (pr * br - pi * bi); }
            u32x4 w; w.x = cvt_pk_bf16(v[0], v[1]); w.y = cvt_pk_bf16(v[2], v[3]); w.z = cvt_pk_bf16(v[4], v[5]); w.w = cvt_pk_bf16(v[6], v[7]);
            *(u32x4*)(Bt1 + ((size_t)g * 512 + 256 + c1) * 256 + kb) = w; }
        for (int q = 0; q < 16; ++q) { const int item = tid + 512 * q; const int c2 = item >> 5, kb = (item & 31) * 8; const int rout = c2 >> 4, o = c2 & 15; const int d = kb >> 7, part = (kb >> 6) & 1, n0 = kb & 63; const int pg_ = (l * 2 + d) * 64 + g;
            const int ex = (d == 0) ? rout + 1 : 16 - rout; const float* cr = INP(I_CRE) + ((size_t)pg_ * 16 + o) * 64 + n0; const float* ci = INP(I_CIM) + ((size_t)pg_ * 16 + o) * 64 + n0;
            float v[8];
#pragma unroll
            for (int e = 0; e < 8; ++e) { const float pr = Pre[(d * 17 + ex) * 64 + n0 + e], pi = Pim[(d * 17 + ex) * 64 + n0 + e]; v[e] = part ? -(cr[e] * pi + ci[e] * pr) : (cr[e] * pr - ci[e] * pi); }
            u32x4 w; w.x = cvt_pk_bf16(v[0], v[1]); w.y = cvt_pk_bf16(v[2], v[3]); w.z = cvt_pk_bf16(v[4], v[5]); w.w = cvt_pk_bf16(v[6], v[7]);
            *(u32x4*)(Bt2 + ((size_t)g * 256 + c2) * 256 + kb) = w; }
        __syncthreads();
    }
}
__device__ __forceinline__ void s5_carry(Frame& F, int cid) {
    const int b = cid >> 7, d = (cid >> 6) & 1, g = cid & 63, n = F.lane;
    const bf16_t* ST = (const bf16_t*)(F.ws + WS_S5ST) + ((size_t)g * S5M + b * 272) * 256 + d * 128 + n; bf16_t* HP = (bf16_t*)(F.ws + WS_S5H) + ((size_t)g * 1280 + b * 272) * 256 + d * 128 + n;
    const float* A16 = (const float*)(F.ws + WS_S5A); const float ar = A16[((d * 64 + g) * 64 + n) * 2], ai = A16[((d * 64 + g) * 64 + n) * 2 + 1];
    float hr = 0.f, hi_ = 0.f;
    for (int k0 = 0; k0 < 272; k0 += 34) {
        float sr[34], si[34]; int cc[34];
#pragma unroll
        for (int e = 0; e < 34; ++e) { const int k = k0 + e; cc[e] = (d == 0) ? k : (k < 16 ? 15 - k : 287 - k); sr[e] = bf1(ST[(size_t)cc[e] * 256]); si[e] = bf1(ST[(size_t)cc[e] * 256 + 64]); }
#pragma unroll
        for (int e = 0; e < 34; ++e) { HP[(size_t)cc[e] * 256] = (bf16_t)(cvt_pk_bf16(hr, 0.f) & 0xffffu); HP[(size_t)cc[e] * 256 + 64] = (bf16_t)(cvt_pk_bf16(hi_, 0.f) & 0xffffu);
            const float nr = ar * hr - ai * hi_ + sr[e], ni = ar * hi_ + ai * hr + si[e]; hr = nr; hi_ = ni; }
    }
}
__device__ __forceinline__ void mixer_finalize(const Args& A_, Frame& F, int l) {
    bf16_t* P = (bf16_t*)(F.ws + WS_PROJ);
    const bf16_t* XC = (const bf16_t*)(F.ws + WS_HM); const bf16_t* YD0 = (const bf16_t*)(F.ws + WS_YD); const bf16_t* YD1 = YD0 + (size_t)R * 1024;
        const int c0 = F.lane * 16;
    for (int row = F.gw; row < R; row += F.NGW) {
        { const float dsk = INP(I_SSDD)[l * 16 + (c0 >> 6)];
          float v[16];
#pragma unroll
          for (int hh = 0; hh < 2; ++hh) { const u32x4 x = *(const u32x4*)(XC + (size_t)row * 2048 + c0 + 8 * hh), y0 = *(const u32x4*)(YD0 + (size_t)row * 1024 + c0 + 8 * hh), y1 = *(const u32x4*)(YD1 + (size_t)row * 1024 + c0 + 8 * hh), z = *(const u32x4*)(P + (size_t)row * LDP + PZ + c0 + 8 * hh);
#define SG(i, wx, wy0, wy1, wz) v[8 * hh + 2 * (i)] = (bflo(wx) * dsk + bflo(wy0) + bflo(wy1)) * bflo(wz); v[8 * hh + 2 * (i) + 1] = (bfhi(wx) * dsk + bfhi(wy0) + bfhi(wy1)) * bfhi(wz);
              SG(0, x.x, y0.x, y1.x, z.x) SG(1, x.y, y0.y, y1.y, z.y) SG(2, x.z, y0.z, y1.z, z.z) SG(3, x.w, y0.w, y1.w, z.w)
#undef SG
          }
          float ss = 0.f;
#pragma unroll
          for (int e = 0; e < 16; ++e) ss += v[e] * v[e];
          ss += shx(ss, 1, F.lane); ss += shx(ss, 2, F.lane); ss += shx(ss, 4, F.lane); ss += shx(ss, 8, F.lane);
          const float rs = 1.0f / sqrtf(ss * (1.f / 256.f) + RMS_EPS);
          const float* nw = INP(I_SSDN) + l * 1024 + c0;
          u32x4 o0, o1;
          o0.x = cvt_pk_bf16(v[0] * rs * nw[0], v[1] * rs * nw[1]); o0.y = cvt_pk_bf16(v[2] * rs * nw[2], v[3] * rs * nw[3]); o0.z = cvt_pk_bf16(v[4] * rs * nw[4], v[5] * rs * nw[5]); o0.w = cvt_pk_bf16(v[6] * rs * nw[6], v[7] * rs * nw[7]);
          o1.x = cvt_pk_bf16(v[8] * rs * nw[8], v[9] * rs * nw[9]); o1.y = cvt_pk_bf16(v[10] * rs * nw[10], v[11] * rs * nw[11]); o1.z = cvt_pk_bf16(v[12] * rs * nw[12], v[13] * rs * nw[13]); o1.w = cvt_pk_bf16(v[14] * rs * nw[14], v[15] * rs * nw[15]);
          *(u32x4*)(P + (size_t)row * LDP + PV + c0) = o0; *(u32x4*)(P + (size_t)row * LDP + PV + c0 + 8) = o1; }
    }
}


__global__ void __launch_bounds__(NWAVES * 64, 2) trunk_fwd(Args args) {
    extern __shared__ __attribute__((aligned(16))) unsigned char lds_raw[];
    Frame F;
    F.lds = (LAS unsigned char*)lds_raw;
    F.tid = threadIdx.x; F.lane = F.tid & 63; F.wave = __builtin_amdgcn_readfirstlane(F.tid >> 6);
    F.G = gridDim.x; { const int bx = blockIdx.x; F.vcu = (F.G % 8 == 0) ? (bx % 8) * (F.G / 8) + bx / 8 : bx; }
    F.gw = F.vcu * NWAVES + F.wave; F.NGW = F.G * NWAVES;
    F.ws = args.ws;
    volatile LAS unsigned* MISC = (volatile LAS unsigned*)(F.lds + MISC_OFF);
    for (int u = F.tid; u < (LDS_BYTES - LDSCTL_OFF) / 4; u += NWAVES * 64) ((LAS unsigned*)(F.lds + LDSCTL_OFF))[u] = 0u;
    __syncthreads();
    if (threadIdx.x < 32) ((LAS unsigned long long*)(F.lds + INTAB_OFF))[threadIdx.x] = (unsigned long long)args.in[threadIdx.x];
    __syncthreads();
    (void)xcd_barrier_post((unsigned*)(args.ws + WS_CTL) + CW_BAR, MISC + 8);
    const int lo = args.ph_lo, hi = args.ph_hi;
    const int wave0 = __builtin_amdgcn_readfirstlane((int)threadIdx.x >> 6);
    int pid = 0;
#define PH_BEGIN if (pid >= lo && pid < hi) { GAS unsigned char* wsg_ = (GAS unsigned char*)args.ws; int tid_; asm volatile("v_mbcnt_lo_u32_b32 %1, -1, 0\n\tv_mbcnt_hi_u32_b32 %1, -1, %1 ; PHASE_MARK_BEGIN %2" : "+s"(wsg_), "=v"(tid_) : "i"(__LINE__) : "memory"); tid_ += wave0 * 64; unsigned char* ws = (unsigned char*)wsg_; F.ws = ws; F.tid = tid_; F.lane = tid_ & 63; F.wave = __builtin_amdgcn_readfirstlane(tid_ >> 6); F.gw = F.vcu * NWAVES + F.wave;
#define PH_END   asm volatile("; PHASE_MARK_END %0" :: "i"(__LINE__)); if (pid + 1 < hi) { XcdBarrier bar_; bar_.bar = (unsigned*)(args.ws + WS_CTL) + CW_BAR; bar_.x = xb_xcc_id(); bar_.st = (volatile LAS unsigned*)(F.lds + MISC_OFF) + 8; xcd_barrier(bar_, wave0 * 64 + lane_now()); } } ++pid;

#define MOD ((float*)(ws + WS_MOD))
#define Hbuf ((float*)(ws + WS_H))
#define HM ((bf16_t*)(ws + WS_HM))
#define PROJ ((bf16_t*)(ws + WS_PROJ))
#define ROPEC ((float*)(ws + WS_ROPE))
#define ROPES (ROPEC + 1024)
#define WGT (ws + WS_W)

    PH_BEGIN
        s5_setup(args, F, 0);
        mod_partials(args, F);
        if (F.gw == 1) { float* idn = (float*)(ws + WS_IDENT); for (int i = F.lane; i < 2048; i += 64) { idn[i] = 1.0f; idn[2048 + i] = 0.0f; } }
        if (F.gw == 0) {
#pragma unroll
            for (int i = 0; i < 16; ++i) { const int idx = i * 64 + F.lane, pos = idx >> 4, f = idx & 15; const float inv = powf(10000.0f, -(float)f / 16.0f); const float ang = (float)pos * inv; ROPEC[idx] = cosf(ang); ROPES[idx] = sinf(ang); } }
    PH_END
    PH_BEGIN
        convert_layer_weights(args, F, 0);
        ln_pass(F, false, nullptr, nullptr, MOD, nullptr, INP(I_X), INP(I_CTX));
    PH_END

    for (int s = 0; s < 6; ++s) {
        const int l = s / 3, j = s - 3 * l;
        if (j != 1) {
            const int f = j >> 1;
            PH_BEGIN
                const int lat = (l == 1 && j == 2); pg8::Gemm g{D, D, D}; pg8::StaticOrder S; S.init(lat ? 64 : NPAN, N13 / 256, F.G, (int)blockIdx.x, HM, D, (const bf16_t*)(WGT + W_13) + (size_t)f * N13 * D, D, D, lat);
                EpiSwiGLU E{PROJ};
                pg8::gemm_phase<EpiSwiGLU, pg8::StaticOrder>(F.lds + RING_OFF, g, S, E, F.tid);
            PH_END
        } else {
            PH_BEGIN
                pg8::Gemm g{D, D, D}; pg8::StaticOrder S; S.init(NPAN, LDP / 256, F.G, (int)blockIdx.x, HM, D, (const bf16_t*)(WGT + W_IN), D, D);
                EpiProj E{PROJ, (float*)(ws + WS_DT), ROPEC, ROPES, (bf16_t*)(ws + WS_O)};
                pg8::gemm_phase<EpiProj, pg8::StaticOrder>(F.lds + RING_OFF, g, S, E, F.tid);
                { const int nfull = (NPAN * (LDP / 256)) % F.G;
                  if ((int)blockIdx.x >= nfull) { const int nw = (F.G - nfull) * NWAVES; for (int t = ((int)blockIdx.x - nfull) * NWAVES + F.wave; t < R / 32; t += nw) dt_tile(F, l, t); } }
            PH_END
            PH_BEGIN
                ssd_conv_pass(args, F, l);
                { pg8::Gemm g{256, 256, 256}; S5AOrder S{F.G, (int)blockIdx.x, (const char*)(ws + WS_O), (const char*)(ws + WS_S5M)};
                  EpiS5A E{(bf16_t*)(ws + WS_YS), (bf16_t*)(ws + WS_S5ST)};
                  pg8::gemm_phase<EpiS5A, S5AOrder>(F.lds + RING_OFF, g, S, E, F.tid); }
            PH_END
            PH_BEGIN
                if (F.wave < 2) s5_carry(F, (int)blockIdx.x * 2 + F.wave);
                ssd_chain_fast(args, F, l, (int)blockIdx.x);
                {
                    const float lam_init = 0.8f - 0.6f * expf(-0.3f * (float)l);
                    const float* lv = INP(I_ALAM) + l * 256;
                    const float s01 = wave_sum(lv[F.lane] * lv[64 + F.lane], F.lane), s23 = wave_sum(lv[128 + F.lane] * lv[192 + F.lane], F.lane);
                    const float lam = expf(s01) - expf(s23) + lam_init;
                    for (int i = 0;; ++i) { const int idx = i * F.G + F.vcu; if (idx >= 512 + (l == 0 ? 32 : 0)) break;
                        int b, h, q0, seq;
                        if (idx < 512) { b = idx >> 7; h = (idx >> 4) & 7; q0 = b * RB + CTX + (idx & 15) * 256; seq = RB; }
                        else { const int k = idx - 512; b = k >> 3; h = k & 7; q0 = b * RB; seq = CTX; }
                        const bf16_t* Q0 = PROJ + (size_t)q0 * LDP + PQ + h * 128; const bf16_t* Kh = PROJ + (size_t)(b * RB) * LDP + PK + h * 128; const bf16_t* Vh = PROJ + (size_t)(b * RB) * LDP + PV + h * 128;
                        attn128::unit((const attn128::bf16*)Q0, (const attn128::bf16*)Kh, (const attn128::bf16*)Vh, PROJ + (size_t)q0 * LDP + PQ + h * 128, seq, (char*)lds_raw + RING_OFF, F.tid, lam, 1.0f - lam_init, INP(I_ASUB) + l * 128);
                    }
                }
            PH_END
            PH_BEGIN
                mixer_finalize(args, F, l);
                { pg8::Gemm g{256, 256, 256}; S5COrder S{F.G, (int)blockIdx.x, (const char*)(ws + WS_S5H), (const char*)((bf16_t*)(ws + WS_S5M) + (size_t)64 * 512 * 256)};
                  EpiS5C E{(const bf16_t*)(ws + WS_YS), PROJ};
                  pg8::gemm_phase<EpiS5C, S5COrder>(F.lds + RING_OFF, g, S, E, F.tid); }
            PH_END
            PH_BEGIN
                pg8::Gemm g{LDP, 1024, 1024}; pg8::StaticOrder S; S.init(l == 1 ? 64 : NPAN, 4, F.G, (int)blockIdx.x, PROJ + PU, LDP, (const bf16_t*)(WGT + W_GLU), 1024, 1024, l == 1);
                EpiGlu E{PROJ, INP(I_GLUB) + l * 1024};
                pg8::gemm_phase<EpiGlu, pg8::StaticOrder>(F.lds + RING_OFF, g, S, E, F.tid);
            PH_END
            PH_BEGIN
                pg8::Gemm g{LDP, 3072, 3072}; pg8::StaticOrder S; S.init(l == 1 ? 64 : NPAN, 8, F.G, (int)blockIdx.x, PROJ, LDP, (const bf16_t*)(WGT + W_B), 3072, 3072, l == 1);
                EpiMerge E{PROJ, HM};
                pg8::gemm_phase<EpiMerge, pg8::StaticOrder, 0, true>(F.lds + RING_OFF, g, S, E, F.tid);
            PH_END
        }
        PH_BEGIN
            const int RK = (j == 1) ? D : DFF; const bf16_t* RA = (j == 1) ? HM : PROJ; const bf16_t* RBt = (j == 1) ? (const bf16_t*)(WGT + W_O) : (const bf16_t*)(WGT + W_2) + (size_t)(j >> 1) * D * DFF;
            const int lat = (l == 1 && j >= 1); pg8::Gemm g{RK, RK, RK}; pg8::StaticOrder S; S.init(64, D / 256, F.G, (int)blockIdx.x, RA, RK, RBt, RK, RK, 1, lat ? 0 : 128);
            const float* lg_ = (s == 0) ? (const float*)(ws + WS_IDENT) : INP(I_LNG) + (size_t)(s - 1) * D; const float* lb_ = (s == 0) ? (const float*)(ws + WS_IDENT) + 2048 : INP(I_LNB) + (size_t)(s - 1) * D;
            EpiResid E{(_Float16*)(ws + WS_H), (float*)(ws + WS_HC), MOD + (size_t)l * 5 * NMOD + (3 * j + 2) * D, lg_, lb_, (const float*)(ws + WS_STATS)};
            pg8::gemm_phase<EpiResid, pg8::StaticOrder>(F.lds + RING_OFF, g, S, E, F.tid);
        PH_END
        PH_BEGIN
            const bool fin = (s == 5);
            const int ln_ = (j == 2) ? l + 1 : l, jn = (j == 2) ? 0 : j + 1;
            ln_pass(F, true, INP(I_LNG) + (size_t)(l * 3 + j) * D, INP(I_LNB) + (size_t)(l * 3 + j) * D, fin ? nullptr : MOD + (size_t)ln_ * 5 * NMOD + 3 * jn * D, fin ? args.out : nullptr);
            if (s == 2) { s5_setup(args, F, 1); __syncthreads(); convert_layer_weights(args, F, 1); }
        PH_END
    }
#undef PH_BEGIN
#undef PH_END
}

static int count_phases() { int n = 2; for (int s = 0; s < 6; ++s) n += ((s % 3) != 1 ? 1 : 6) + 2; return n; }
extern "C" void kernel_launch(void* const* d_in, const int* in_sizes, int n_in, void* d_out, int out_size, void* d_ws, size_t ws_size, hipStream_t stream) {
    static int grid = 0;
    if (grid == 0) {
        if (n_in != 32 || out_size != NB * SEQ * D || ws_size < WS_END) { fprintf(stderr, "kernel_launch: unexpected shapes (n_in %d, out %d, ws %zu < %zu)\n", n_in, out_size, ws_size, (size_t)WS_END); grid = -1; return; }
        int dev = 0, cus = 0, per_cu = 0;
        if (hipGetDevice(&dev) != hipSuccess || hipDeviceGetAttribute(&cus, hipDeviceAttributeMultiprocessorCount, dev) != hipSuccess) { grid = -1; return; }
        if (hipFuncSetAttribute((const void*)trunk_fwd, hipFuncAttributeMaxDynamicSharedMemorySize, LDS_BYTES) != hipSuccess) { fprintf(stderr, "kernel_launch: hipFuncSetAttribute failed\n"); grid = -1; return; }
        if (hipOccupancyMaxActiveBlocksPerMultiprocessor(&per_cu, (const void*)trunk_fwd, NWAVES * 64, LDS_BYTES) != hipSuccess || per_cu < 1) fprintf(stderr, "kernel_launch: occupancy query says %d\n", per_cu);
        (void)hipGetLastError();
        if (cus != 256) { fprintf(stderr, "kernel_launch: this kernel deals its SSD chains / carries / attention units over exactly 256 workgroups (one per CU); device reports %d CUs; nothing launched\n", cus); grid = -1; return; }
        grid = cus;
    }
    if (grid < 0) return;
    (void)in_sizes;
    if (hipMemsetAsync((char*)d_ws + WS_CTL, 0, 2 * MiB  , stream) != hipSuccess) return;
    Args a{};
    for (int i = 0; i < 32; ++i) a.in[i] = (const float*)d_in[i];
    a.out = (float*)d_out; a.ws = (unsigned char*)d_ws;
    const int nph = count_phases();
#if MK_PER_PHASE
    for (int p = 0; p < nph; ++p) { a.ph_lo = p; a.ph_hi = p + 1; hipLaunchKernelGGL(trunk_fwd, dim3(grid), dim3(NWAVES * 64), LDS_BYTES, stream, a); }
#else
    a.ph_lo = 0; a.ph_hi = nph;
    hipLaunchKernelGGL(trunk_fwd, dim3(grid), dim3(NWAVES * 64), LDS_BYTES, stream, a);
#endif
    const hipError_t le = hipPeekAtLastError();
    if (le != hipSuccess) fprintf(stderr, "kernel_launch: launch failed: %s\n", hipGetErrorName(le));
}
```

Before: 9.920 ms.

## Batch epilogue loads ahead of compute and relayout S5 scratch buffers

Several epilogues and passes (RoPE, GLU, merge gate, S5C, mod partials, layernorm, mixer finalize) now issue all their global loads up front, then wait once before computing, so memory latency overlaps instead of being serialized per element. The S5 local-output buffer gets a per-lane fragment layout, so the S5A/S5C epilogues write and read contiguous 32-byte chunks. The S5 state matrix column order is interleaved so real/imag parts are read as one packed 32-bit word, and a gate-quantization buffer is moved to avoid overlap. The cost is higher register pressure and a layout change that every producer and consumer must agree on.

Measured after the change: 9.616 ms. 3.1% less time.

```diff
diff --git a/kernel.hip b/kernel.hip
--- a/kernel.hip
+++ b/kernel.hip
@@ -49,7 +49,7 @@
 constexpr size_t WS_S5H = 1143 * MiB;
 constexpr size_t WS_S5M = 1183 * MiB;
 constexpr size_t WS_S5A = 1207 * MiB;
-constexpr size_t WS_GQ0 = WS_O + 34 * MiB, WS_GQ1 = WS_YS + 34 * MiB, WS_GQ2 = 1208 * MiB;
+constexpr size_t WS_GQ0 = WS_O + 34 * MiB, WS_GQ1 = WS_S5ST + 34 * MiB  , WS_GQ2 = 1208 * MiB;
 constexpr size_t WS_END = 1242 * MiB;
 __device__ __forceinline__ size_t gq_off(int j) { return j == 0 ? WS_GQ0 : (j == 1 ? WS_GQ1 : WS_GQ2); }
 constexpr int S5M = 1088;
@@ -284,11 +284,16 @@
         const int mode = (pn < 8) ? ((pp != 0) ? 1 : 0) : ((pn >= 12 && pn < 16) ? 2 : 0);
         const float sc = (pn < 4) ? QSCALE : 1.0f;
 #pragma unroll
-        for (int ai = 0; ai < 2; ++ai)
+        for (int ai = 0; ai < 2; ++ai) {
+          f32x4 csv[4], snv[4];
+          if (mode == 1) {
+#pragma unroll
+              for (int m = 0; m < 4; ++m) { const int rl = ai * 128 + wr * 64 + m * 16 + fr; const int t = (pp - 1) * 256 + rl; const int pos = (wc & 1) ? (t & 63) : (t >> 6); csv[m] = *(const f32x4*)(rc + pos * 16 + 4 * fq); snv[m] = *(const f32x4*)(rs + pos * 16 + 4 * fq); }
+              asm volatile("s_waitcnt vmcnt(0)" ::: "memory"); }
 #pragma unroll
             for (int m = 0; m < 4; ++m) { const int rl = ai * 128 + wr * 64 + m * 16 + fr; bf16_t* rowp = P + (size_t)(u.pm * 256 + rl) * LDP + col0;
                 f32x4 cs = (f32x4){1.f, 1.f, 1.f, 1.f}, sn = (f32x4){0.f, 0.f, 0.f, 0.f};
-                if (mode == 1) { const int t = (pp - 1) * 256 + rl; const int pos = (wc & 1) ? (t & 63) : (t >> 6); cs = *(const f32x4*)(rc + pos * 16 + 4 * fq); sn = *(const f32x4*)(rs + pos * 16 + 4 * fq); }
+                if (mode == 1) { cs = csv[m]; sn = snv[m]; }
 #pragma unroll
                 for (int bj = 0; bj < 2; ++bj) { f32x4 v0 = acc[ai][bj][m][0], v1 = acc[ai][bj][m][1];
                     if (mode == 1) { const f32x4 o0 = v0 * cs - v1 * sn, o1 = v1 * cs + v0 * sn; v0 = o0; v1 = o1; }
@@ -301,24 +306,37 @@
                         *(u32x2*)u2 = a0; *(u32x2*)(u2 + (size_t)R * 16) = a1; continue; }
                     v0 = v0 * sc; v1 = v1 * sc;
                     u32x2 w0, w1; w0.x = cvt_pk_bf16(v0[0], v0[1]); w0.y = cvt_pk_bf16(v0[2], v0[3]); w1.x = cvt_pk_bf16(v1[0], v1[1]); w1.y = cvt_pk_bf16(v1[2], v1[3]);
-                    *(u32x2*)(rowp + bj * 128) = w0; *(u32x2*)(rowp + bj * 128 + 16) = w1; } }
+                    *(u32x2*)(rowp + bj * 128) = w0; *(u32x2*)(rowp + bj * 128 + 16) = w1; } } }
     }
 };
 struct EpiGlu {
     bf16_t* P; const float* bias;
     __device__ __forceinline__ void operator()(const f32x4 (&acc)[2][2][4][2], const pg8::Unit& u, int wr, int wc, int, int) const { const int ln_ = lane_now(); const int fr = ln_ & 15, fq = ln_ >> 4;
         const int row0 = u.pm * 256 + wr * 64 + fr, col0 = u.pn * 256 + wc * 32 + 4 * fq;
-#pragma unroll
-        for (int ai = 0; ai < 2; ++ai)
+        f32x4 bv[2][2];
+#pragma unroll
+        for (int bj = 0; bj < 2; ++bj)
+#pragma unroll
+            for (int n = 0; n < 2; ++n) bv[bj][n] = *(const f32x4*)(bias + col0 + bj * 128 + n * 16);
+#pragma unroll
+        for (int ai = 0; ai < 2; ++ai) {
+            u32x2 tv[4][2][2];
+#pragma unroll
+            for (int m = 0; m < 4; ++m)
+#pragma unroll
+                for (int bj = 0; bj < 2; ++bj)
+#pragma unroll
+                    for (int n = 0; n < 2; ++n) tv[m][bj][n] = *(const u32x2*)(P + (size_t)(row0 + ai * 128 + m * 16) * LDP + PU + col0 + bj * 128 + n * 16);
+            asm volatile("s_waitcnt vmcnt(0)" ::: "memory");
 #pragma unroll
             for (int m = 0; m < 4; ++m) { bf16_t* rowp = P + (size_t)(row0 + ai * 128 + m * 16) * LDP;
 #pragma unroll
                 for (int bj = 0; bj < 2; ++bj)
 #pragma unroll
-                    for (int n = 0; n < 2; ++n) { const int c = col0 + bj * 128 + n * 16; const f32x4 bv = *(const f32x4*)(bias + c); const u32x2 tv = *(const u32x2*)(rowp + PU + c);
-                        const f32x4 a = acc[ai][bj][m][n] + bv; u32x2 w;
-                        w.x = cvt_pk_bf16(bflo(tv.x) * sigmoidf_(a[0]), bfhi(tv.x) * sigmoidf_(a[1])); w.y = cvt_pk_bf16(bflo(tv.y) * sigmoidf_(a[2]), bfhi(tv.y) * sigmoidf_(a[3]));
-                        *(u32x2*)(rowp + PK + c) = w; } }
+                    for (int n = 0; n < 2; ++n) { const int c = col0 + bj * 128 + n * 16; const u32x2 t = tv[m][bj][n];
+                        const f32x4 a = acc[ai][bj][m][n] + bv[bj][n]; u32x2 w;
+                        w.x = cvt_pk_bf16(bflo(t.x) * sigmoidf_(a[0]), bfhi(t.x) * sigmoidf_(a[1])); w.y = cvt_pk_bf16(bflo(t.y) * sigmoidf_(a[2]), bfhi(t.y) * sigmoidf_(a[3]));
+                        *(u32x2*)(rowp + PK + c) = w; } } }
     }
 };
 struct EpiMerge {
@@ -348,10 +366,16 @@
     }
     __device__ __forceinline__ void operator()(const f32x4 (&acc)[2][2][4][2], const pg8::Unit& u, int wr, int wc, int, int) const { const int ln_ = lane_now(); const int fr = ln_ & 15, fq = ln_ >> 4;
         const int row0 = u.pm * 256 + wr * 64 + fr, col0 = u.pn * 256 + wc * 32 + 4 * fq; const unsigned char* gl = gbase(u, 2, wr, wc, ln_);
+        u32x4 gq[2][4];
 #pragma unroll
         for (int ai = 0; ai < 2; ++ai)
 #pragma unroll
-            for (int m = 0; m < 4; ++m) { const size_t row = (size_t)(row0 + ai * 128 + m * 16); const u32x4 g4 = *(const u32x4*)(gl + (ai * 4 + m) * 16);
+            for (int m = 0; m < 4; ++m) gq[ai][m] = *(const u32x4*)(gl + (ai * 4 + m) * 16);
+        asm volatile("s_waitcnt vmcnt(0)" ::: "memory");
+#pragma unroll
+        for (int ai = 0; ai < 2; ++ai)
+#pragma unroll
+            for (int m = 0; m < 4; ++m) { const size_t row = (size_t)(row0 + ai * 128 + m * 16); const u32x4 g4 = gq[ai][m];
 #pragma unroll
                 for (int bj = 0; bj < 2; ++bj)
 #pragma unroll
@@ -372,9 +396,18 @@
     }
 };
 struct EpiS5A {
-    bf16_t* YL; bf16_t* ST;
+    unsigned char* YLF; bf16_t* ST;
     __device__ __forceinline__ void operator()(const f32x4 (&acc)[2][2][4][2], const pg8::Unit& u, int wr, int wc, int, int) const { const int ln_ = lane_now(); const int fr = ln_ & 15, fq = ln_ >> 4;
         const int g = u.aux;
+        if (u.pn == 0) { unsigned char* yl = YLF + ((size_t)((g * 5 + u.pm) * 512 + (wr * 4 + wc) * 64 + ln_)) * 256;
+#pragma unroll
+            for (int ai = 0; ai < 2; ++ai)
+#pragma unroll
+                for (int m = 0; m < 4; ++m) { u32x4 w0, w1;
+                    w0.x = cvt_pk_bf16(acc[ai][0][m][0][0], acc[ai][0][m][0][1]); w0.y = cvt_pk_bf16(acc[ai][0][m][0][2], acc[ai][0][m][0][3]); w0.z = cvt_pk_bf16(acc[ai][0][m][1][0], acc[ai][0][m][1][1]); w0.w = cvt_pk_bf16(acc[ai][0][m][1][2], acc[ai][0][m][1][3]);
+                    w1.x = cvt_pk_bf16(acc[ai][1][m][0][0], acc[ai][1][m][0][1]); w1.y = cvt_pk_bf16(acc[ai][1][m][0][2], acc[ai][1][m][0][3]); w1.z = cvt_pk_bf16(acc[ai][1][m][1][0], acc[ai][1][m][1][1]); w1.w = cvt_pk_bf16(acc[ai][1][m][1][2], acc[ai][1][m][1][3]);
+                    *(u32x4*)(yl + (ai * 4 + m) * 32) = w0; *(u32x4*)(yl + (ai * 4 + m) * 32 + 16) = w1; }
+            return; }
 #pragma unroll
         for (int ai = 0; ai < 2; ++ai)
 #pragma unroll
@@ -383,8 +416,7 @@
                 for (int bj = 0; bj < 2; ++bj)
 #pragma unroll
                     for (int n = 0; n < 2; ++n) { const f32x4 v = acc[ai][bj][m][n];
-                        if (u.pn == 0) { const int rho = 8 * bj + 2 * wc + n; u32x2 w; w.x = cvt_pk_bf16(v[0], v[1]); w.y = cvt_pk_bf16(v[2], v[3]); *(u32x2*)(YL + (size_t)(16 * mr + rho) * 1024 + 16 * g + 4 * fq) = w; }
-                        else { u32x2 w; w.x = cvt_pk_bf16(v[0], v[1]); w.y = cvt_pk_bf16(v[2], v[3]); *(u32x2*)(ST + ((size_t)g * S5M + mr) * 256 + bj * 128 + wc * 32 + n * 16 + 4 * fq) = w; } } } }
+                        u32x2 w; w.x = cvt_pk_bf16(v[0], v[1]); w.y = cvt_pk_bf16(v[2], v[3]); *(u32x2*)(ST + ((size_t)g * S5M + mr) * 256 + bj * 128 + wc * 32 + n * 16 + 4 * fq) = w; } } }
     }
 };
 struct S5COrder {
@@ -396,19 +428,25 @@
     }
 };
 struct EpiS5C {
-    const bf16_t* YL; bf16_t* P;
+    const unsigned char* YLF; bf16_t* P;
     __device__ __forceinline__ void operator()(const f32x4 (&acc)[2][2][4][2], const pg8::Unit& u, int wr, int wc, int, int) const { const int ln_ = lane_now(); const int fr = ln_ & 15, fq = ln_ >> 4;
-        const int g = u.aux;
+        const int g = u.aux; const unsigned char* yl = YLF + ((size_t)((g * 5 + u.pm) * 512 + (wr * 4 + wc) * 64 + ln_)) * 256;
+        u32x4 y0[2][4], y1[2][4];
 #pragma unroll
         for (int ai = 0; ai < 2; ++ai)
 #pragma unroll
+            for (int m = 0; m < 4; ++m) { y0[ai][m] = *(const u32x4*)(yl + (ai * 4 + m) * 32); y1[ai][m] = *(const u32x4*)(yl + (ai * 4 + m) * 32 + 16); }
+        asm volatile("s_waitcnt vmcnt(0)" ::: "memory");
+#pragma unroll
+        for (int ai = 0; ai < 2; ++ai)
+#pragma unroll
             for (int m = 0; m < 4; ++m) { const int mr = u.pm * 256 + ai * 128 + wr * 64 + m * 16 + fr; if (mr < S5M) {
 #pragma unroll
                 for (int bj = 0; bj < 2; ++bj)
 #pragma unroll
                     for (int n = 0; n < 2; ++n) { const int rho = 8 * bj + 2 * wc + n; const size_t row = (size_t)(16 * mr + rho);
-                        const u32x2 yl = *(const u32x2*)(YL + row * 1024 + 16 * g + 4 * fq); f32x4 v = acc[ai][bj][m][n];
-                        v[0] += bflo(yl.x); v[1] += bfhi(yl.x); v[2] += bflo(yl.y); v[3] += bfhi(yl.y);
+                        const u32x4 yy = bj ? y1[ai][m] : y0[ai][m]; const unsigned ya = n ? yy.z : yy.x, yb = n ? yy.w : yy.y; f32x4 v = acc[ai][bj][m][n];
+                        v[0] += bflo(ya); v[1] += bfhi(ya); v[2] += bflo(yb); v[3] += bfhi(yb);
 #pragma unroll
                         for (int e = 0; e < 4; ++e) { const float x = v[e]; const float inner = 0.7978845608028654f * (x + 0.044715f * x * x * x); const float th = 1.0f - 2.0f * __builtin_amdgcn_rcpf(1.0f + __builtin_amdgcn_exp2f(2.8853900817779268f * inner)); v[e] = 0.5f * x * (1.0f + th); }
                         u32x2 w; w.x = cvt_pk_bf16(v[0], v[1]); w.y = cvt_pk_bf16(v[2], v[3]); *(u32x2*)(P + row * LDP + PU + 16 * g + 4 * fq) = w; } } }
@@ -704,27 +742,43 @@
 }
 __device__ __forceinline__ void mod_partials(const Args& A_, Frame& F) {
     float* MODw = (float*)(F.ws + WS_MOD);
+    LAS float* sl = (LAS float*)(F.lds + RING_OFF + 98304 + F.wave * 4096);
     for (int it = F.gw; it < 2 * 72 * 16; it += F.NGW) {
         const int l = it / (72 * 16), r = it % (72 * 16), ks = r / 72, cg = r % 72;
         const int col = cg * 256 + F.lane * 4; const float* w = INP(I_WMOD) + ((size_t)l * D + ks * 128) * NMOD + col;
+        const float* c = INP(I_C) + ks * 128; const float* cc = INP(I_CCTX) + ks * 128;
+#pragma unroll
+        for (int h = 0; h < 2; ++h) { const int k = F.lane + 64 * h;
+            sl[0 * 128 + k] = siluf_(c[k]); sl[1 * 128 + k] = siluf_(c[D + k]); sl[2 * 128 + k] = siluf_(c[2 * D + k]); sl[3 * 128 + k] = siluf_(c[3 * D + k]); sl[4 * 128 + k] = siluf_(cc[k]); }
+        LDS_WAIT(); asm volatile("" ::: "memory");
         f32x4 a0 = {0.f, 0.f, 0.f, 0.f}, a1 = a0, a2 = a0, a3 = a0, a4 = a0;
-        const float* c = INP(I_C) + ks * 128; const float* cc = INP(I_CCTX) + ks * 128;
-#pragma unroll 16
-        for (int k = 0; k < 128; ++k) { const f32x4 wv = *(const f32x4*)(w + (size_t)k * NMOD);
-            a0 += wv * siluf_(c[k]); a1 += wv * siluf_(c[D + k]); a2 += wv * siluf_(c[2 * D + k]); a3 += wv * siluf_(c[3 * D + k]); a4 += wv * siluf_(cc[k]); }
+        for (int k0 = 0; k0 < 128; k0 += 16) {
+            f32x4 wv[16];
+#pragma unroll
+            for (int e = 0; e < 16; ++e) wv[e] = *(const f32x4*)(w + (size_t)(k0 + e) * NMOD);
+            asm volatile("s_waitcnt vmcnt(0)" ::: "memory");
+#pragma unroll
+            for (int e = 0; e < 16; ++e) { a0 += wv[e] * sl[0 * 128 + k0 + e]; a1 += wv[e] * sl[1 * 128 + k0 + e]; a2 += wv[e] * sl[2 * 128 + k0 + e]; a3 += wv[e] * sl[3 * 128 + k0 + e]; a4 += wv[e] * sl[4 * 128 + k0 + e]; }
+        }
         const int r9 = col / D; const float sc = (r9 == 2 || r9 == 8) ? 0.5f : 1.0f;
         if (ks == 0) { const f32x4 bv = *(const f32x4*)(INP(I_BMOD) + (size_t)l * NMOD + col); a0 += bv; a1 += bv; a2 += bv; a3 += bv; a4 += bv; }
         float* o = MODw + (size_t)l * 5 * NMOD + col;
 #pragma unroll
         for (int e = 0; e < 4; ++e) { unsafeAtomicAdd(o + e, a0[e] * sc); unsafeAtomicAdd(o + NMOD + e, a1[e] * sc); unsafeAtomicAdd(o + 2 * NMOD + e, a2[e] * sc); unsafeAtomicAdd(o + 3 * NMOD + e, a3[e] * sc); unsafeAtomicAdd(o + 4 * NMOD + e, a4[e] * sc); }
+        LDS_WAIT(); asm volatile("" ::: "memory");
     }
 }
 __device__ __forceinline__ void ln_pass(Frame& F, bool do_ln, const float* lng, const float* lnb, const float* modnext  , float* out, const float* xin = nullptr, const float* cin = nullptr) {
     _Float16* H = (_Float16*)(F.ws + WS_H); float* HC = (float*)(F.ws + WS_HC); bf16_t* HM = (bf16_t*)(F.ws + WS_HM); float* ST = (float*)(F.ws + WS_STATS);
+    f32x4 G[8], Bv[8];
+    if (do_ln) {
+#pragma unroll
+        for (int i = 0; i < 8; ++i) { G[i] = *(const f32x4*)(lng + 256 * i + 4 * F.lane); Bv[i] = *(const f32x4*)(lnb + 256 * i + 4 * F.lane); }
+    }
     for (int row = F.gw; row < R; row += F.NGW) {
         const int b = row / RB, rr = row % RB; const bool isctx = rr < CTX; const int mi = isctx ? 4 : b;
         float* hc = HC + ((size_t)b * CTX + rr) * D; _Float16* hr = H + (size_t)row * D;
-        f32x4 v[8]; float s = 0.f;
+        f32x4 v[8], sh4[8], sc4[8]; float s = 0.f;
         if (xin) { const float* src = isctx ? cin + ((size_t)b * CTX + rr) * D : xin + ((size_t)b * SEQ + (rr - CTX)) * D;
 #pragma unroll
             for (int i = 0; i < 8; ++i) v[i] = *(const f32x4*)(src + 256 * i + 4 * F.lane);
@@ -735,6 +789,10 @@
 #pragma unroll
             for (int i = 0; i < 8; ++i) v[i] = ld_h4(hr + 256 * i + 4 * F.lane);
         }
+        if (modnext) { const float* sh = modnext + (size_t)mi * NMOD; const float* sc = sh + D;
+#pragma unroll
+            for (int i = 0; i < 8; ++i) { sh4[i] = *(const f32x4*)(sh + 256 * i + 4 * F.lane); sc4[i] = *(const f32x4*)(sc + 256 * i + 4 * F.lane); } }
+        asm volatile("s_waitcnt vmcnt(0)" ::: "memory");
 #pragma unroll
         for (int i = 0; i < 8; ++i) s += (v[i][0] + v[i][1]) + (v[i][2] + v[i][3]);
         if (do_ln) {
@@ -744,7 +802,7 @@
             const float rstd = 1.0f / sqrtf(wave_sum(s2, F.lane) * (1.f / D) + LN_EPS);
             if (!isctx && F.lane == 0) *(f32x2*)(ST + (size_t)row * 2) = (f32x2){mean, rstd};
 #pragma unroll
-            for (int i = 0; i < 8; ++i) { const f32x4 g = *(const f32x4*)(lng + 256 * i + 4 * F.lane), bb = *(const f32x4*)(lnb + 256 * i + 4 * F.lane); v[i] = v[i] * rstd * g + bb; if (isctx) *(f32x4*)(hc + 256 * i + 4 * F.lane) = v[i] * DN_ALPHA; }
+            for (int i = 0; i < 8; ++i) { v[i] = v[i] * rstd * G[i] + Bv[i]; if (isctx) *(f32x4*)(hc + 256 * i + 4 * F.lane) = v[i] * DN_ALPHA; }
         } else if (isctx) {
 #pragma unroll
             for (int i = 0; i < 8; ++i) *(f32x4*)(hc + 256 * i + 4 * F.lane) = v[i] * DN_ALPHA;
@@ -754,9 +812,8 @@
             if (F.lane == 0) *(f32x2*)(ST + (size_t)row * 2) = (f32x2){0.f, 1.f};
         }
         if (modnext) {
-            const float* sh = modnext + (size_t)mi * NMOD; const float* sc = sh + D;
-#pragma unroll
-            for (int i = 0; i < 8; ++i) { const f32x4 a = *(const f32x4*)(sh + 256 * i + 4 * F.lane), c = *(const f32x4*)(sc + 256 * i + 4 * F.lane); const f32x4 m = v[i] * (c + 1.0f) + a;
+#pragma unroll
+            for (int i = 0; i < 8; ++i) { const f32x4 m = v[i] * (sc4[i] + 1.0f) + sh4[i];
                 u32x2 w; w.x = cvt_pk_bf16(m[0], m[1]); w.y = cvt_pk_bf16(m[2], m[3]); *(u32x2*)(HM + (size_t)row * D + 256 * i + 4 * F.lane) = w; }
         }
         if (out && !isctx) { float* orow = out + ((size_t)b * SEQ + (rr - CTX)) * D;
@@ -926,7 +983,7 @@
                 if (rin == rout && i == o) x += INP(I_S5D)[l * 1024 + 16 * g + i]; v[e] = x; }
             u32x4 w; w.x = cvt_pk_bf16(v[0], v[1]); w.y = cvt_pk_bf16(v[2], v[3]); w.z = cvt_pk_bf16(v[4], v[5]); w.w = cvt_pk_bf16(v[6], v[7]);
             *(u32x4*)(Bt1 + ((size_t)g * 512 + c1) * 256 + kb) = w; }
-        for (int q = 0; q < 16; ++q) { const int item = tid + 512 * q; const int c1 = item >> 5, kb = (item & 31) * 8; const int rin = kb >> 4, i0 = kb & 15; const int d = c1 >> 7, part = (c1 >> 6) & 1, n = c1 & 63;
+        for (int q = 0; q < 16; ++q) { const int item = tid + 512 * q; const int c1 = item >> 5, kb = (item & 31) * 8; const int rin = kb >> 4, i0 = kb & 15; const int d = c1 >> 7, part = c1 & 1, n = (c1 >> 1) & 63;
             const int ex = (d == 0) ? 15 - rin : rin; const float pr = Pre[(d * 17 + ex) * 64 + n], pi = Pim[(d * 17 + ex) * 64 + n];
             float v[8];
 #pragma unroll
@@ -945,16 +1002,19 @@
 }
 __device__ __forceinline__ void s5_carry(Frame& F, int cid) {
     const int b = cid >> 7, d = (cid >> 6) & 1, g = cid & 63, n = F.lane;
-    const bf16_t* ST = (const bf16_t*)(F.ws + WS_S5ST) + ((size_t)g * S5M + b * 272) * 256 + d * 128 + n; bf16_t* HP = (bf16_t*)(F.ws + WS_S5H) + ((size_t)g * 1280 + b * 272) * 256 + d * 128 + n;
+    const unsigned* ST = (const unsigned*)((const bf16_t*)(F.ws + WS_S5ST) + ((size_t)g * S5M + b * 272) * 256 + d * 128) + n;
+    bf16_t* HP = (bf16_t*)(F.ws + WS_S5H) + ((size_t)g * 1280 + b * 272) * 256 + d * 128 + n;
     const float* A16 = (const float*)(F.ws + WS_S5A); const float ar = A16[((d * 64 + g) * 64 + n) * 2], ai = A16[((d * 64 + g) * 64 + n) * 2 + 1];
     float hr = 0.f, hi_ = 0.f;
     for (int k0 = 0; k0 < 272; k0 += 34) {
-        float sr[34], si[34]; int cc[34];
-#pragma unroll
-        for (int e = 0; e < 34; ++e) { const int k = k0 + e; cc[e] = (d == 0) ? k : (k < 16 ? 15 - k : 287 - k); sr[e] = bf1(ST[(size_t)cc[e] * 256]); si[e] = bf1(ST[(size_t)cc[e] * 256 + 64]); }
-#pragma unroll
-        for (int e = 0; e < 34; ++e) { HP[(size_t)cc[e] * 256] = (bf16_t)(cvt_pk_bf16(hr, 0.f) & 0xffffu); HP[(size_t)cc[e] * 256 + 64] = (bf16_t)(cvt_pk_bf16(hi_, 0.f) & 0xffffu);
-            const float nr = ar * hr - ai * hi_ + sr[e], ni = ar * hi_ + ai * hr + si[e]; hr = nr; hi_ = ni; }
+        unsigned wv[34];
+#pragma unroll
+        for (int e = 0; e < 34; ++e) { const int k = k0 + e; const int cc = (d == 0) ? k : (k < 16 ? 15 - k : 287 - k); wv[e] = ST[(size_t)cc * 128]; }
+        asm volatile("s_waitcnt vmcnt(0)" ::: "memory");
+#pragma unroll
+        for (int e = 0; e < 34; ++e) { const int k = k0 + e; const int cc = (d == 0) ? k : (k < 16 ? 15 - k : 287 - k);
+            HP[(size_t)cc * 256] = (bf16_t)(cvt_pk_bf16(hr, 0.f) & 0xffffu); HP[(size_t)cc * 256 + 64] = (bf16_t)(cvt_pk_bf16(hi_, 0.f) & 0xffffu);
+            const float sr = bflo(wv[e]), si = bfhi(wv[e]); const float nr = ar * hr - ai * hi_ + sr, ni = ar * hi_ + ai * hr + si; hr = nr; hi_ = ni; }
     }
 }
 __device__ __forceinline__ void mixer_finalize(const Args& A_, Frame& F, int l) {
@@ -963,6 +1023,7 @@
         const int c0 = F.lane * 16;
     for (int row = F.gw; row < R; row += F.NGW) {
         { const float dsk = INP(I_SSDD)[l * 16 + (c0 >> 6)];
+          const float* nwp = INP(I_SSDN) + l * 1024 + c0;
           float v[16];
 #pragma unroll
           for (int hh = 0; hh < 2; ++hh) { const u32x4 x = *(const u32x4*)(XC + (size_t)row * 2048 + c0 + 8 * hh), y0 = *(const u32x4*)(YD0 + (size_t)row * 1024 + c0 + 8 * hh), y1 = *(const u32x4*)(YD1 + (size_t)row * 1024 + c0 + 8 * hh), z = *(const u32x4*)(P + (size_t)row * LDP + PZ + c0 + 8 * hh);
@@ -975,7 +1036,8 @@
           for (int e = 0; e < 16; ++e) ss += v[e] * v[e];
           ss += shx(ss, 1, F.lane); ss += shx(ss, 2, F.lane); ss += shx(ss, 4, F.lane); ss += shx(ss, 8, F.lane);
           const float rs = 1.0f / sqrtf(ss * (1.f / 256.f) + RMS_EPS);
-          const float* nw = INP(I_SSDN) + l * 1024 + c0;
+          const f32x4 n0 = *(const f32x4*)(nwp), n1 = *(const f32x4*)(nwp + 4), n2 = *(const f32x4*)(nwp + 8), n3 = *(const f32x4*)(nwp + 12);
+          const float nw[16] = {n0[0], n0[1], n0[2], n0[3], n1[0], n1[1], n1[2], n1[3], n2[0], n2[1], n2[2], n2[3], n3[0], n3[1], n3[2], n3[3]};
           u32x4 o0, o1;
           o0.x = cvt_pk_bf16(v[0] * rs * nw[0], v[1] * rs * nw[1]); o0.y = cvt_pk_bf16(v[2] * rs * nw[2], v[3] * rs * nw[3]); o0.z = cvt_pk_bf16(v[4] * rs * nw[4], v[5] * rs * nw[5]); o0.w = cvt_pk_bf16(v[6] * rs * nw[6], v[7] * rs * nw[7]);
           o1.x = cvt_pk_bf16(v[8] * rs * nw[8], v[9] * rs * nw[9]); o1.y = cvt_pk_bf16(v[10] * rs * nw[10], v[11] * rs * nw[11]); o1.z = cvt_pk_bf16(v[12] * rs * nw[12], v[13] * rs * nw[13]); o1.w = cvt_pk_bf16(v[14] * rs * nw[14], v[15] * rs * nw[15]);
@@ -1045,7 +1107,7 @@
             PH_BEGIN
                 ssd_conv_pass(args, F, l);
                 { pg8::Gemm g{256, 256, 256}; S5AOrder S{F.G, (int)blockIdx.x, (const char*)(ws + WS_O), (const char*)(ws + WS_S5M)};
-                  EpiS5A E{(bf16_t*)(ws + WS_YS), (bf16_t*)(ws + WS_S5ST)};
+                  EpiS5A E{(unsigned char*)(ws + WS_YS), (bf16_t*)(ws + WS_S5ST)};
                   pg8::gemm_phase<EpiS5A, S5AOrder>(F.lds + RING_OFF, g, S, E, F.tid); }
             PH_END
             PH_BEGIN
@@ -1068,7 +1130,7 @@
             PH_BEGIN
                 mixer_finalize(args, F, l);
                 { pg8::Gemm g{256, 256, 256}; S5COrder S{F.G, (int)blockIdx.x, (const char*)(ws + WS_S5H), (const char*)((bf16_t*)(ws + WS_S5M) + (size_t)64 * 512 * 256)};
-                  EpiS5C E{(const bf16_t*)(ws + WS_YS), PROJ};
+                  EpiS5C E{(const unsigned char*)(ws + WS_YS), PROJ};
                   pg8::gemm_phase<EpiS5C, S5COrder>(F.lds + RING_OFF, g, S, E, F.tid); }
             PH_END
             PH_BEGIN
```
